# Optimization experiments

Hardware: AMD Instinct MI355X
Metric: run time of the kernel (lower is better)

## Reference

```python
"""Hybrid decoder layer: a macaron pair of half-step SwiGLU FFNs around a Griffin-style
gated parallel merge of two causal token mixers sharing one normalised input and one
combined input projection:
  (A) LongNet-style dilated sliding-window attention, three head groups with
      (window, dilation) = (128,1), (512,4), (2048,16), partial rotary (first quarter of
      each head, theta 500000), group outputs merged by their softmax denominators;
  (B) RWKV-7 time mixing (token shift, data-dependent decay, in-context learning rate,
      vector-valued delta-rule state update, per-head group norm, bonus term, output gate).
Each branch is projected to D_MODEL, multiplied by a per-channel sigmoid gate computed
from the normalised input, summed, and passed through one output projection.

Input  x: (BATCH, SEQ, D_MODEL) float32 residual stream (all other inputs are weights).
Output  : (BATCH, SEQ, D_MODEL), after DEPTH layers and a final RMSNorm.
"""
import jax
import jax.numpy as jnp
from jax import lax

D_MODEL = 1024
BATCH = 8
SEQ = 8192
DEPTH = 1

NORM_EPS = 1e-6
D_FF = 2816

ATTN_HEAD_DIM = 64
ATTN_HEADS_PER_GROUP = 4
ATTN_GROUPS = ((128, 1), (512, 4), (2048, 16))
N_ATTN_GROUPS = 3
ATTN_WIDTH = N_ATTN_GROUPS * ATTN_HEADS_PER_GROUP * ATTN_HEAD_DIM
ATTN_OUT_WIDTH = ATTN_HEADS_PER_GROUP * ATTN_HEAD_DIM
ROPE_THETA = 500000.0
ROPE_DIM = ATTN_HEAD_DIM // 4

RWKV_HEAD_DIM = 64
RWKV_WIDTH = D_MODEL
RWKV_HEADS = RWKV_WIDTH // RWKV_HEAD_DIM
DECAY_LORA = 64
ICLR_LORA = 64
GATE_LORA = 160
RWKV_GN_EPS = 64e-5
RWKV_STREAM = 3 * RWKV_WIDTH + DECAY_LORA + ICLR_LORA + GATE_LORA

IN_COLS = 3 * ATTN_WIDTH + RWKV_STREAM + 2 * D_MODEL


def rms_norm(x, gain):
    xf = x.astype(jnp.float32)
    y = xf * lax.rsqrt(jnp.mean(xf * xf, axis=-1, keepdims=True) + NORM_EPS)
    return (y * gain.astype(jnp.float32)).astype(x.dtype)


def swiglu(h, w_gate, w_up, w_down):
    return (jax.nn.silu(h @ w_gate) * (h @ w_up)) @ w_down


def partial_rope(x, positions):
    half = ROPE_DIM // 2
    inv_freq = jnp.power(ROPE_THETA, -jnp.arange(half, dtype=jnp.float32) * (2.0 / ROPE_DIM))
    ang = positions.astype(jnp.float32)[:, None] * inv_freq[None, :]
    cos = jnp.cos(ang)[None, :, None, :]
    sin = jnp.sin(ang)[None, :, None, :]
    xr = x[..., :ROPE_DIM].astype(jnp.float32)
    x1, x2 = xr[..., :half], xr[..., half:]
    rot = jnp.concatenate([x1 * cos - x2 * sin, x2 * cos + x1 * sin], axis=-1).astype(x.dtype)
    return jnp.concatenate([rot, x[..., ROPE_DIM:]], axis=-1)


def dilated_group(q, k, v, window, dilation):
    '''Causal dilated sliding window: query t attends t, t-d, ..., t-window.
    q, k, v: (B, S, H, Dh). Keys are gathered by stride: the sequence is split into
    `dilation` residue classes, each a subsequence where the pattern is a plain band of
    n = window // dilation previous elements plus self, swept in banded query blocks of n.
    Returns unnormalised output (B,S,H,Dh), row max (B,S,H), denominator (B,S,H), float32.'''
    B, S, H, Dh = q.shape
    n = window // dilation
    L = S // dilation
    nb = -(-L // n)
    Lp = nb * n

    def to_sub(t):
        t = t.reshape(B, L, dilation, H, Dh).transpose(0, 2, 3, 1, 4)
        t = jnp.pad(t, ((0, 0), (0, 0), (0, 0), (0, Lp - L), (0, 0)))
        return t.reshape(B, dilation, H, nb, n, Dh)

    def with_prev(t):
        prev = jnp.pad(t, ((0, 0), (0, 0), (0, 0), (1, 0), (0, 0), (0, 0)))[:, :, :, :-1]
        return jnp.concatenate([prev, t], axis=4)

    def from_sub(t):
        t = t.reshape(B, dilation, H, Lp, t.shape[-1])[:, :, :, :L]
        return t.transpose(0, 3, 1, 2, 4).reshape(B, S, H, t.shape[-1])

    qb = to_sub(q)
    kw = with_prev(to_sub(k))
    vw = with_prev(to_sub(v))
    s = jnp.einsum('brhiqd,brhikd->brhiqk', qb, kw, preferred_element_type=jnp.float32)
    qi = jnp.arange(n)[:, None]
    ki = jnp.arange(2 * n)[None, :]
    rel = qi + n - ki
    band = (rel >= 0) & (rel <= n)
    blk = jnp.arange(nb)[:, None, None]
    valid = band[None] & ((blk > 0) | (ki[None] >= n))
    s = jnp.where(valid, s, -jnp.inf)
    m = jnp.max(s, axis=-1)
    p = jnp.exp(s - m[..., None])
    l = jnp.sum(p, axis=-1)
    acc = jnp.einsum('brhiqk,brhikd->brhiqd', p, vw.astype(jnp.float32))
    return from_sub(acc), from_sub(m[..., None])[..., 0], from_sub(l[..., None])[..., 0]


def dilated_attention(qkv, positions):
    B, S, _ = qkv.shape
    G, Hg, Dh = N_ATTN_GROUPS, ATTN_HEADS_PER_GROUP, ATTN_HEAD_DIM
    q, k, v = jnp.split(qkv, 3, axis=-1)
    q = partial_rope(q.reshape(B, S, G * Hg, Dh), positions) * (Dh ** -0.5)
    k = partial_rope(k.reshape(B, S, G * Hg, Dh), positions)
    v = v.reshape(B, S, G * Hg, Dh)
    accs, ms, ls = [], [], []
    for g, (window, dilation) in enumerate(ATTN_GROUPS):
        sl = slice(g * Hg, (g + 1) * Hg)
        acc, m, l = dilated_group(q[:, :, sl], k[:, :, sl], v[:, :, sl], window, dilation)
        accs.append(acc)
        ms.append(m)
        ls.append(l)
    m_all = jnp.stack(ms)
    c = jnp.exp(m_all - jnp.max(m_all, axis=0))
    num = jnp.sum(c[..., None] * jnp.stack(accs), axis=0)
    den = jnp.sum(c * jnp.stack(ls), axis=0)
    out = (num / den[..., None]).astype(qkv.dtype)
    return out.reshape(B, S, Hg * Dh)


def token_shift(z, mu):
    prev = jnp.pad(z, ((0, 0), (1, 0), (0, 0)))[:, :-1]
    return z + (prev - z) * mu


def wkv7_scan(r, w, k, v, a, b):
    '''RWKV-7 recurrence per head, state S (B,H,Nv,Nk):
    S_t = S_{t-1} diag(w_t) + (S_{t-1} a_t) b_t^T + v_t k_t^T ;  y_t = S_t r_t.
    Inputs (B,S,H,N) float32; returns (B,S,H,N).'''
    B, S, H, N = r.shape

    def step(state, inp):
        r_t, w_t, k_t, v_t, a_t, b_t = inp
        sa = jnp.einsum('bhvk,bhk->bhv', state, a_t)
        state = (state * w_t[:, :, None, :] + sa[..., None] * b_t[:, :, None, :]
                 + v_t[..., None] * k_t[:, :, None, :])
        return state, jnp.einsum('bhvk,bhk->bhv', state, r_t)

    xs = tuple(jnp.moveaxis(t.astype(jnp.float32), 1, 0) for t in (r, w, k, v, a, b))
    _, ys = lax.scan(step, jnp.zeros((B, H, N, N), jnp.float32), xs)
    return jnp.moveaxis(ys, 0, 1)


def rwkv7_time_mix(z, w0, w2, a0, a2, g2, k_k, k_a, r_k, ln_w, ln_b, w_out):
    B, S, _ = z.shape
    RW, H, N = RWKV_WIDTH, RWKV_HEADS, RWKV_HEAD_DIM
    o1, o2, o3 = RW, 2 * RW, 3 * RW
    o4, o5 = o3 + DECAY_LORA, o3 + DECAY_LORA + ICLR_LORA
    r, k, v = z[..., :o1], z[..., o1:o2], z[..., o2:o3]
    zw, za, zg = z[..., o3:o4], z[..., o4:o5], z[..., o5:]
    logw = -jax.nn.softplus(-(w0 + jnp.tanh(zw) @ w2)) - 0.5
    decay = jnp.exp(-jnp.exp(logw.astype(jnp.float32)))
    a = jax.nn.sigmoid(a0 + za @ a2)
    g = jax.nn.sigmoid(zg) @ g2
    kk = (k * k_k).astype(jnp.float32).reshape(B, S, H, N)
    kk = kk / jnp.maximum(jnp.sqrt(jnp.sum(kk * kk, axis=-1, keepdims=True)), 1e-12)
    k = k * (1.0 + (a - 1.0) * k_a)
    rh = r.reshape(B, S, H, N).astype(jnp.float32)
    kh = k.reshape(B, S, H, N).astype(jnp.float32)
    vh = v.reshape(B, S, H, N).astype(jnp.float32)
    ah = a.reshape(B, S, H, N).astype(jnp.float32)
    y = wkv7_scan(rh, decay.reshape(B, S, H, N), kh, vh, -kk, kk * ah)
    mu = jnp.mean(y, axis=-1, keepdims=True)
    var = jnp.mean(jnp.square(y - mu), axis=-1, keepdims=True)
    yn = ((y - mu) * lax.rsqrt(var + RWKV_GN_EPS)).reshape(B, S, RW)
    yn = yn * ln_w.astype(jnp.float32) + ln_b.astype(jnp.float32)
    bonus = (jnp.sum(rh * kh * r_k.astype(jnp.float32), axis=-1, keepdims=True) * vh).reshape(B, S, RW)
    return ((yn + bonus) * g.astype(jnp.float32)).astype(z.dtype) @ w_out


def hybrid_mixer(h, positions, w_in, gate_bias, attn_w_up, rwkv_mu, rwkv_w0, rwkv_w2, rwkv_a0,
                 rwkv_a2, rwkv_g2, rwkv_k_k, rwkv_k_a, rwkv_r_k, rwkv_ln_w, rwkv_ln_b,
                 rwkv_w_out, w_o):
    proj = h @ w_in
    aw, rs = 3 * ATTN_WIDTH, RWKV_STREAM
    gates = jax.nn.sigmoid(proj[..., aw + rs:] + gate_bias)
    y_attn = dilated_attention(proj[..., :aw], positions) @ attn_w_up
    y_rwkv = rwkv7_time_mix(token_shift(proj[..., aw:aw + rs], rwkv_mu), rwkv_w0, rwkv_w2,
                            rwkv_a0, rwkv_a2, rwkv_g2, rwkv_k_k, rwkv_k_a, rwkv_r_k,
                            rwkv_ln_w, rwkv_ln_b, rwkv_w_out)
    merged = gates[..., :D_MODEL] * y_attn + gates[..., D_MODEL:] * y_rwkv
    return merged @ w_o


def setup_inputs(seed: int = 0) -> dict:
    key = jax.random.key(seed)
    ks = iter(jax.random.split(key, 40))
    f32 = jnp.float32

    def nrm(shape, scale):
        return jax.random.normal(next(ks), shape, f32) * scale

    def gain(shape):
        return 1.0 + 0.05 * jax.random.normal(next(ks), shape, f32)

    L, D, F = DEPTH, D_MODEL, D_FF
    RW, H, N = RWKV_WIDTH, RWKV_HEADS, RWKV_HEAD_DIM
    return {
        'x': nrm((BATCH, SEQ, D), 1.0),
        'ffn1_norm': gain((L, D)),
        'ffn1_w_gate': nrm((L, D, F), D ** -0.5),
        'ffn1_w_up': nrm((L, D, F), D ** -0.5),
        'ffn1_w_down': nrm((L, F, D), F ** -0.5),
        'mix_norm': gain((L, D)),
        'w_in': nrm((L, D, IN_COLS), D ** -0.5),
        'gate_bias': nrm((L, 2 * D), 0.1),
        'attn_w_up': nrm((L, ATTN_OUT_WIDTH, D), ATTN_OUT_WIDTH ** -0.5),
        'rwkv_mu': jax.random.uniform(next(ks), (L, RWKV_STREAM), f32),
        'rwkv_w0': jax.random.uniform(next(ks), (L, RW), f32, -6.0, -1.0),
        'rwkv_w2': nrm((L, DECAY_LORA, RW), 0.1 * DECAY_LORA ** -0.5),
        'rwkv_a0': nrm((L, RW), 0.1),
        'rwkv_a2': nrm((L, ICLR_LORA, RW), 0.1 * ICLR_LORA ** -0.5),
        'rwkv_g2': nrm((L, GATE_LORA, RW), GATE_LORA ** -0.5),
        'rwkv_k_k': 0.85 + 0.05 * jax.random.normal(next(ks), (L, RW), f32),
        'rwkv_k_a': gain((L, RW)),
        'rwkv_r_k': nrm((L, H, N), 0.1),
        'rwkv_ln_w': gain((L, RW)),
        'rwkv_ln_b': nrm((L, RW), 0.02),
        'rwkv_w_out': nrm((L, RW, D), RW ** -0.5),
        'w_o': nrm((L, D, D), D ** -0.5),
        'ffn2_norm': gain((L, D)),
        'ffn2_w_gate': nrm((L, D, F), D ** -0.5),
        'ffn2_w_up': nrm((L, D, F), D ** -0.5),
        'ffn2_w_down': nrm((L, F, D), F ** -0.5),
        'final_norm': gain((D,)),
    }


def reference(x, ffn1_norm, ffn1_w_gate, ffn1_w_up, ffn1_w_down, mix_norm, w_in, gate_bias,
              attn_w_up, rwkv_mu, rwkv_w0, rwkv_w2, rwkv_a0, rwkv_a2, rwkv_g2, rwkv_k_k,
              rwkv_k_a, rwkv_r_k, rwkv_ln_w, rwkv_ln_b, rwkv_w_out, w_o, ffn2_norm,
              ffn2_w_gate, ffn2_w_up, ffn2_w_down, final_norm):
    positions = jnp.arange(x.shape[1], dtype=jnp.int32)
    for layer in range(DEPTH):
        x = x + 0.5 * swiglu(rms_norm(x, ffn1_norm[layer]), ffn1_w_gate[layer],
                             ffn1_w_up[layer], ffn1_w_down[layer])
        x = x + hybrid_mixer(rms_norm(x, mix_norm[layer]), positions, w_in[layer],
                             gate_bias[layer], attn_w_up[layer], rwkv_mu[layer],
                             rwkv_w0[layer], rwkv_w2[layer], rwkv_a0[layer], rwkv_a2[layer],
                             rwkv_g2[layer], rwkv_k_k[layer], rwkv_k_a[layer],
                             rwkv_r_k[layer], rwkv_ln_w[layer], rwkv_ln_b[layer],
                             rwkv_w_out[layer], w_o[layer])
        x = x + 0.5 * swiglu(rms_norm(x, ffn2_norm[layer]), ffn2_w_gate[layer],
                             ffn2_w_up[layer], ffn2_w_down[layer])
    return rms_norm(x, final_norm)
```

## Files before the change

kernel.hip:

```cpp
#include <hip/hip_runtime.h>
#include <hip/hip_cooperative_groups.h>
#include <cstdio>
#include <cstdint>
namespace cg = cooperative_groups;

#ifndef MK_MULTI
#define MK_MULTI 0
#endif
#ifndef ATT_REP
#define ATT_REP 1
#endif
#ifndef PROBE_MASK
#define PROBE_MASK 0u
#endif

namespace pg8 {
#define PG8_LAS __attribute__((address_space(3)))
typedef unsigned short bf16_t;
typedef short bf16x8 __attribute__((ext_vector_type(8)));
typedef float f32x4 __attribute__((ext_vector_type(4)));
typedef unsigned u32x4 __attribute__((ext_vector_type(4)));
constexpr int BM = 256, BK = 64, HALF = 128, HTB = HALF * BK * 2, STAGE_BYTES = 8 * HTB, NXCD = 8, WGM = 8;

__host__ __device__ __forceinline__ int lds_byte(int r, int c) { const int st = (r >> 4) * 2 + (c >> 5), rr = r & 15, cc = c & 31, ob = rr * 64 + cc * 2; return st * 1024 + (ob ^ (((ob >> 9) & 1) << 5)); }
__host__ __device__ __forceinline__ void stage_rc(int b, int& R, int& C) { const int st = b / 1024, sb = b % 1024, swz = sb ^ (((sb >> 9) & 1) << 5); R = (st >> 1) * 16 + swz / 64; C = (st & 1) * 32 + (swz % 64) / 2; }
__host__ __device__ __forceinline__ int perm32(int rho) { const int n = rho >> 4, i = rho & 15; return 8 * (i >> 2) + 4 * n + (i & 3); }

struct Unit { int pm, pn; };
struct Gemm { const bf16_t* A; const bf16_t* Bt; int M, N, K, lda, ldb; };

struct StaticOrder {
    int nM, nN, nwg, G, c;
    __host__ __device__ void init(int M, int N, int G_, int c_) { nM = M / BM; nN = N / BM; nwg = nM * nN; G = G_; c = c_; }
    __host__ __device__ bool next(int i, Unit& u) const {
        const long L = (long)i * G + c; if (L >= nwg) return false;
        int wgid = (int)L; { const int q = nwg / NXCD, r = nwg % NXCD, xcd = wgid % NXCD, off = wgid / NXCD; wgid = (xcd < r ? xcd * (q + 1) : r * (q + 1) + (xcd - r) * q) + off; }
        const int nig = WGM * nN, gid = wgid / nig, fm = gid * WGM, gsz = (nM - fm) < WGM ? (nM - fm) : WGM;
        u.pm = fm + ((wgid % nig) % gsz); u.pn = (wgid % nig) / gsz; return true;
    }
};

__device__ __forceinline__ unsigned cvt_pk_bf16(float lo, float hi) { unsigned r; asm volatile("v_cvt_pk_bf16_f32 %0, %1, %2" : "=v"(r) : "v"(lo), "v"(hi)); return r; }

template <class Op> struct EpiOp {
    Op op;
    __device__ __forceinline__ void operator()(const f32x4 (&acc)[2][2][4][2], const Unit& u, int wr, int wc, int fr, int fq) const {
#pragma unroll
        for (int ai = 0; ai < 2; ++ai)
#pragma unroll
            for (int m = 0; m < 4; ++m) {
                const int row = u.pm * BM + ai * HALF + wr * 64 + m * 16 + fr;
                op(acc[ai][0][m][0], acc[ai][0][m][1], acc[ai][1][m][0], acc[ai][1][m][1], row, u.pn, wc, fq);
            }
    }
};

template <class Epi, class Sched>
__device__ __forceinline__ void gemm_phase(PG8_LAS unsigned char* lds, const Gemm g, const Sched& S, const Epi& E) {
    int tid_ = threadIdx.x; asm volatile("" : "+v"(tid_));
    const int tid = tid_, wid = __builtin_amdgcn_readfirstlane(tid >> 6), lane = tid & 63, wr = wid >> 2, wc = wid & 3, fr = lane & 15, fq = lane >> 4;
    const int K = g.K, nt = K / BK;
    unsigned voffA[2], voffB[2];
#pragma unroll
    for (int i = 0; i < 2; ++i) { int R, C; stage_rc(tid * 16 + i * 8192, R, C); const int Rb = (R & ~31) + perm32(R & 31);
        voffA[i] = (unsigned)(R * g.lda + C) * 2u; voffB[i] = (unsigned)(Rb * g.ldb + C) * 2u; }
    const size_t kstep = (size_t)(BK * 2);
    const size_t hstepA = (size_t)HALF * g.lda * 2, hstepB = (size_t)HALF * g.ldb * 2;
    const size_t tstepA = 2 * hstepA, tstepB = 2 * hstepB;
    const unsigned ldsw = (unsigned)wid * 1024u;
    const int aoff = lds_byte(wr * 64 + fr, fq * 8), boff = lds_byte(wc * 32 + fr, fq * 8);
#define PG8_SA(b, h) (((b) * 2 + (h)) * HTB)
#define PG8_SB(b, h) ((4 + (b) * 2 + (h)) * HTB)
#define PG8_STAGE(bufoff, gbase, voff) do { _Pragma("unroll") for (int _i = 0; _i < 2; ++_i) \
        __builtin_amdgcn_global_load_lds((const unsigned*)((const char*)(gbase) + (voff)[_i]), (PG8_LAS unsigned*)(lds + (bufoff) + ldsw + _i * 8192), 16, 0, 0); } while (0)
#define PG8_LDA(dst, b, h) do { _Pragma("unroll") for (int m = 0; m < 4; ++m) _Pragma("unroll") for (int k = 0; k < 2; ++k) dst[m][k] = *(const PG8_LAS bf16x8*)(lds + PG8_SA(b, h) + aoff + m * 2048 + k * 1024); } while (0)
#define PG8_LDB(dst, b, h) do { _Pragma("unroll") for (int n = 0; n < 2; ++n) _Pragma("unroll") for (int k = 0; k < 2; ++k) dst[n][k] = *(const PG8_LAS bf16x8*)(lds + PG8_SB(b, h) + boff + n * 2048 + k * 1024); } while (0)
#define PG8_MMA(ai, bj, At, Bt) do { __builtin_amdgcn_s_setprio(1); _Pragma("unroll") for (int m = 0; m < 4; ++m) _Pragma("unroll") for (int n = 0; n < 2; ++n) _Pragma("unroll") for (int k = 0; k < 2; ++k) \
        acc[ai][bj][m][n] = __builtin_amdgcn_mfma_f32_16x16x32_bf16(Bt[n][k], At[m][k], acc[ai][bj][m][n], 0, 0, 0); __builtin_amdgcn_s_setprio(0); } while (0)
#define PG8_WAIT_V(n) asm volatile("s_waitcnt vmcnt(" #n ")" ::: "memory")
#define PG8_WAIT_L(n) asm volatile("s_waitcnt lgkmcnt(" #n ")" ::: "memory")
#define PG8_BAR __builtin_amdgcn_s_barrier()
#define PG8_SCHED __builtin_amdgcn_sched_barrier(0)
    Unit cur, nxt; int ui = 0;
    if (!S.next(0, cur)) return;
    f32x4 acc[2][2][4][2];
#pragma unroll
    for (int a = 0; a < 2; ++a)
#pragma unroll
        for (int b = 0; b < 2; ++b)
#pragma unroll
            for (int m = 0; m < 4; ++m)
#pragma unroll
                for (int n = 0; n < 2; ++n) acc[a][b][m][n] = (f32x4){0.f, 0.f, 0.f, 0.f};
    bf16x8 At[4][2], B0[2][2], B1[2][2];
    const char* cA = (const char*)g.A + (size_t)cur.pm * tstepA; const char* cB = (const char*)g.Bt + (size_t)cur.pn * tstepB;
    PG8_STAGE(PG8_SB(0, 0), cB, voffB); PG8_STAGE(PG8_SB(0, 1), cB + hstepB, voffB); PG8_STAGE(PG8_SA(0, 0), cA, voffA); PG8_STAGE(PG8_SA(0, 1), cA + hstepA, voffA);
    if (wr == 1) PG8_BAR;
    PG8_WAIT_V(2); PG8_BAR;
    PG8_STAGE(PG8_SB(1, 0), cB + kstep, voffB); PG8_STAGE(PG8_SA(1, 0), cA + kstep, voffA); PG8_STAGE(PG8_SB(1, 1), cB + hstepB + kstep, voffB);
    PG8_WAIT_V(6); PG8_BAR;
    for (;;) {
        const bool has_next = S.next(ui + 1, nxt);
        const char* nA = has_next ? (const char*)g.A + (size_t)nxt.pm * tstepA : cA; const char* nB = has_next ? (const char*)g.Bt + (size_t)nxt.pn * tstepB : cB;
        for (int t = 0; t < nt; t += 2) {
            const bool last = (t == nt - 2);
            const char* a1 = cA + (size_t)(t + 1) * kstep;
            const char* a2 = last ? nA : cA + (size_t)(t + 2) * kstep; const char* b2 = last ? nB : cB + (size_t)(t + 2) * kstep;
            const char* a3 = a2 + kstep; const char* b3 = b2 + kstep;
            PG8_LDB(B0, 0, 0); PG8_LDB(B1, 0, 1); PG8_SCHED; PG8_LDA(At, 0, 0); PG8_STAGE(PG8_SA(1, 1), a1 + hstepA, voffA);
            PG8_WAIT_V(8); PG8_WAIT_L(0); PG8_BAR; PG8_MMA(0, 0, At, B0); PG8_MMA(0, 1, At, B1); PG8_BAR; PG8_SCHED;
            PG8_LDA(At, 0, 1); PG8_STAGE(PG8_SB(0, 0), b2, voffB); PG8_STAGE(PG8_SB(0, 1), b2 + hstepB, voffB); PG8_STAGE(PG8_SA(0, 0), a2, voffA);
            PG8_WAIT_V(8); PG8_WAIT_L(0); PG8_BAR; PG8_MMA(1, 0, At, B0); PG8_MMA(1, 1, At, B1); PG8_BAR; PG8_SCHED;
            PG8_LDB(B0, 1, 0); PG8_LDB(B1, 1, 1); PG8_SCHED; PG8_LDA(At, 1, 0); PG8_STAGE(PG8_SA(0, 1), a2 + hstepA, voffA);
            PG8_WAIT_V(8); PG8_WAIT_L(0); PG8_BAR; PG8_MMA(0, 0, At, B0); PG8_MMA(0, 1, At, B1); PG8_BAR; PG8_SCHED;
            PG8_LDA(At, 1, 1); PG8_STAGE(PG8_SB(1, 0), b3, voffB); PG8_STAGE(PG8_SB(1, 1), b3 + hstepB, voffB); PG8_STAGE(PG8_SA(1, 0), a3, voffA);
            PG8_WAIT_V(8); PG8_WAIT_L(0); PG8_BAR; PG8_MMA(1, 0, At, B0); PG8_MMA(1, 1, At, B1); PG8_BAR; PG8_SCHED;
        }
        if (wr == 0) PG8_BAR;
        E(acc, cur, wr, wc, fr, fq);
        if (!has_next) break;
#pragma unroll
        for (int a = 0; a < 2; ++a)
#pragma unroll
            for (int b = 0; b < 2; ++b)
#pragma unroll
                for (int m = 0; m < 4; ++m)
#pragma unroll
                    for (int n = 0; n < 2; ++n) acc[a][b][m][n] = (f32x4){0.f, 0.f, 0.f, 0.f};
        cur = nxt; cA = nA; cB = nB; ++ui;
        if (wr == 1) PG8_BAR;
    }
    PG8_WAIT_V(0);
    PG8_BAR;
#undef PG8_SA
#undef PG8_SB
#undef PG8_STAGE
#undef PG8_LDA
#undef PG8_LDB
#undef PG8_MMA
#undef PG8_WAIT_V
#undef PG8_WAIT_L
#undef PG8_BAR
#undef PG8_SCHED
}
}

using pg8::bf16_t; using pg8::f32x4; using pg8::u32x4; using pg8::bf16x8;
typedef unsigned u32x2 __attribute__((ext_vector_type(2)));
#define LAS __attribute__((address_space(3)))

constexpr int BATCH = 8, SEQ = 8192, D = 1024, FF = 2816, M = BATCH * SEQ;
constexpr int AW = 768, RS = 3360, INC = 7712;
constexpr int LAW = 384;
constexpr int NWAVES = 8, NT = 512;
constexpr float NORM_EPS = 1e-6f, GN_EPS = 64e-5f;

constexpr size_t MiB = 1u << 20;
constexpr size_t WS_WGU1 = 1 * MiB;
constexpr size_t WS_WD1 = WS_WGU1 + 11 * MiB;
constexpr size_t WS_WGU2 = WS_WD1 + 5 * MiB + MiB / 2;
constexpr size_t WS_WD2 = WS_WGU2 + 11 * MiB;
constexpr size_t WS_WIN = WS_WD2 + 5 * MiB + MiB / 2;
constexpr size_t WS_WUP = WS_WIN + 15 * MiB + MiB / 2;
constexpr size_t WS_WOUT = WS_WUP + MiB / 2;
constexpr size_t WS_WO = WS_WOUT + 2 * MiB;
constexpr size_t WS_LW = WS_WO + 2 * MiB;
constexpr size_t WS_LA2 = WS_LW + MiB / 4;
constexpr size_t WS_LG = WS_LA2 + MiB / 4;
constexpr size_t WS_ROPE = WS_LG + MiB / 2;
static_assert(WS_ROPE + MiB / 2 <= 56 * MiB, "weights region");
constexpr size_t WS_LA = 56 * MiB;
constexpr size_t WS_HALO = 104 * MiB;
constexpr size_t WS_HALOLA = 104 * MiB;
constexpr size_t WS_BC = 111 * MiB;
constexpr size_t WS_LSE = 115 * MiB;
constexpr size_t WS_BRKR = 118 * MiB;
constexpr size_t CH = 128 * MiB;
constexpr size_t WS_C0 = 128 * MiB;
#define WS_C(i) (WS_C0 + (size_t)(i) * CH)
constexpr size_t WS_END = 1024 * MiB;
constexpr int LDS_BYTES = 147456;

__device__ __forceinline__ float bf2f(unsigned short h) { return __uint_as_float(((unsigned)h) << 16); }
__device__ __forceinline__ float bflo(unsigned w) { return __uint_as_float(w << 16); }
__device__ __forceinline__ float bfhi(unsigned w) { return __uint_as_float(w & 0xffff0000u); }
__device__ __forceinline__ unsigned pk2(float lo, float hi) { return pg8::cvt_pk_bf16(lo, hi); }
__device__ __forceinline__ void unpack8(const u32x4 w, float (&f)[8]) { f[0] = bflo(w.x); f[1] = bfhi(w.x); f[2] = bflo(w.y); f[3] = bfhi(w.y); f[4] = bflo(w.z); f[5] = bfhi(w.z); f[6] = bflo(w.w); f[7] = bfhi(w.w); }
__device__ __forceinline__ u32x4 pack8(const float (&f)[8]) { u32x4 w; w.x = pk2(f[0], f[1]); w.y = pk2(f[2], f[3]); w.z = pk2(f[4], f[5]); w.w = pk2(f[6], f[7]); return w; }
__device__ __forceinline__ float sigm(float x) { return __builtin_amdgcn_rcpf(1.f + __expf(-x)); }
__device__ __forceinline__ float wave_sum(float v) {
#pragma unroll
    for (int o = 1; o < 64; o <<= 1) v += __shfl_xor(v, o);
    return v;
}

struct OpGateUp {
    bf16_t* H;
    __device__ __forceinline__ void operator()(const f32x4 g0, const f32x4 g1, const f32x4 u0, const f32x4 u1, int row, int pn, int wc, int fq) const {
        const int col = pn * 128 + wc * 32 + 8 * fq; float o[8];
#pragma unroll
        for (int i = 0; i < 4; ++i) { o[i] = g0[i] * sigm(g0[i]) * u0[i]; o[4 + i] = g1[i] * sigm(g1[i]) * u1[i]; }
        *(u32x4*)(H + (size_t)row * FF + col) = pack8(o);
    }
};
struct OpStoreBf16 {
    bf16_t* O; int ld; float scale;
    __device__ __forceinline__ void operator()(const f32x4 a0, const f32x4 a1, const f32x4 b0, const f32x4 b1, int row, int pn, int wc, int fq) const {
        const int col = pn * 256 + wc * 32 + 8 * fq; float o[8];
#pragma unroll
        for (int i = 0; i < 4; ++i) { o[i] = a0[i] * scale; o[4 + i] = a1[i] * scale; }
        *(u32x4*)(O + (size_t)row * ld + col) = pack8(o);
#pragma unroll
        for (int i = 0; i < 4; ++i) { o[i] = b0[i] * scale; o[4 + i] = b1[i] * scale; }
        *(u32x4*)(O + (size_t)row * ld + col + 128) = pack8(o);
    }
};
struct OpRes {
    const float* base; const bf16_t* dlt; float* out; float scale;
    __device__ __forceinline__ void half(const f32x4 a0, const f32x4 a1, size_t off) const {
        f32x4 r0 = a0 * scale, r1 = a1 * scale;
        if (base) { r0 += *(const f32x4*)(base + off); r1 += *(const f32x4*)(base + off + 4); }
        if (dlt) { float d[8]; unpack8(*(const u32x4*)(dlt + off), d); r0 += (f32x4){d[0], d[1], d[2], d[3]}; r1 += (f32x4){d[4], d[5], d[6], d[7]}; }
        *(f32x4*)(out + off) = r0; *(f32x4*)(out + off + 4) = r1;
    }
    __device__ __forceinline__ void operator()(const f32x4 a0, const f32x4 a1, const f32x4 b0, const f32x4 b1, int row, int pn, int wc, int fq) const {
        const size_t off = (size_t)row * D + pn * 256 + wc * 32 + 8 * fq;
        half(a0, a1, off); half(b0, b1, off + 128);
    }
};
struct OpAttnQKV {
    bf16_t* q; bf16_t* k; bf16_t* v; const float* rope;
    __device__ __forceinline__ void half(const f32x4 a0, const f32x4 a1, bf16_t* dst, int row, int wc, int fq, int which) const {
        float o[8];
#pragma unroll
        for (int i = 0; i < 4; ++i) { o[i] = a0[i]; o[4 + i] = a1[i]; }
        if (which < 2 && (wc & 1) == 0) {
            float p[8];
#pragma unroll
            for (int i = 0; i < 8; ++i) p[i] = __shfl_xor(o[i], 16);
            if (fq < 2) {
                const float* cs = rope + (size_t)(row & (SEQ - 1)) * 16;
                const f32x4 c0 = *(const f32x4*)(cs), c1 = *(const f32x4*)(cs + 4), s0 = *(const f32x4*)(cs + 8), s1 = *(const f32x4*)(cs + 12);
                const float sg = fq == 0 ? -1.f : 1.f;
#pragma unroll
                for (int i = 0; i < 4; ++i) { o[i] = o[i] * c0[i] + sg * p[i] * s0[i]; o[4 + i] = o[4 + i] * c1[i] + sg * p[4 + i] * s1[i]; }
            }
        }
        if (which == 0) {
#pragma unroll
            for (int i = 0; i < 8; ++i) o[i] *= 0.125f;
        }
        *(u32x4*)dst = pack8(o);
    }
    __device__ __forceinline__ void operator()(const f32x4 a0, const f32x4 a1, const f32x4 b0, const f32x4 b1, int row, int pn, int wc, int fq) const {
        const int which = pn / 3, col = (pn - which * 3) * 256 + wc * 32 + 8 * fq;
        bf16_t* base = q + (size_t)which * (CH / 2) + (size_t)row * AW + col;
        half(a0, a1, base, row, wc, fq, which); half(b0, b1, base + 128, row, wc, fq, which);
    }
};
struct OpRwkvZ {
    bf16_t* r; bf16_t* k; bf16_t* v; bf16_t* la; bf16_t* halo; bf16_t* halola;
    __device__ __forceinline__ void operator()(const f32x4 a0, const f32x4 a1, const f32x4 b0, const f32x4 b1, int row, int pn, int wc, int fq) const {
        float o0[8], o1[8];
#pragma unroll
        for (int i = 0; i < 4; ++i) { o0[i] = a0[i]; o0[4 + i] = a1[i]; o1[i] = b0[i]; o1[4 + i] = b1[i]; }
        const u32x4 w0 = pack8(o0), w1 = pack8(o1);
        const bool hrow = (row & 31) == 31;
        if (pn < 12) {
            const int s = pn >> 2, col = (pn & 3) * 256 + wc * 32 + 8 * fq;
            bf16_t* dst = r + (size_t)s * (CH / 2) + (size_t)row * D + col;
            *(u32x4*)dst = w0; *(u32x4*)(dst + 128) = w1;
        } else {
            const int col = (pn - 12) * 256 + wc * 32 + 8 * fq;
            if (col < 288) { *(u32x4*)(la + (size_t)row * LAW + col) = w0; if (hrow) *(u32x4*)(halola + (size_t)(row >> 5) * LAW + col) = w0; }
            if (col + 128 < 288) { *(u32x4*)(la + (size_t)row * LAW + col + 128) = w1; if (hrow) *(u32x4*)(halola + (size_t)(row >> 5) * LAW + col + 128) = w1; }
        }
    }
};
struct OpGates {
    bf16_t* ga; bf16_t* gr; const float* bias;
    __device__ __forceinline__ void operator()(const f32x4 a0, const f32x4 a1, const f32x4 b0, const f32x4 b1, int row, int pn, int wc, int fq) const {
        const int s = pn >> 2, col = (pn & 3) * 256 + wc * 32 + 8 * fq; const float* bp = bias + s * 1024 + col;
        bf16_t* dst = ga + (size_t)s * (CH / 2) + (size_t)row * D + col; float o[8];
        { const f32x4 c0 = *(const f32x4*)bp, c1 = *(const f32x4*)(bp + 4);
#pragma unroll
          for (int i = 0; i < 4; ++i) { o[i] = sigm(a0[i] + c0[i]); o[4 + i] = sigm(a1[i] + c1[i]); }
          *(u32x4*)dst = pack8(o); }
        { const f32x4 c0 = *(const f32x4*)(bp + 128), c1 = *(const f32x4*)(bp + 132);
#pragma unroll
          for (int i = 0; i < 4; ++i) { o[i] = sigm(b0[i] + c0[i]); o[4 + i] = sigm(b1[i] + c1[i]); }
          *(u32x4*)(dst + 128) = pack8(o); }
    }
};
template <int MODE> struct OpLora {
    bf16_t* O; const float* p0;
    __device__ __forceinline__ float f(float x) const { const float s = sigm(x); return MODE == 0 ? 1.f - __expf(-0.60653065971f * s) : s; }
    __device__ __forceinline__ void operator()(const f32x4 a0, const f32x4 a1, const f32x4 b0, const f32x4 b1, int row, int pn, int wc, int fq) const {
        const int col = pn * 256 + wc * 32 + 8 * fq; const float* bp = p0 + col; bf16_t* dst = O + (size_t)row * D + col; float o[8];
        { const f32x4 c0 = *(const f32x4*)bp, c1 = *(const f32x4*)(bp + 4);
#pragma unroll
          for (int i = 0; i < 4; ++i) { o[i] = f(a0[i] + c0[i]); o[4 + i] = f(a1[i] + c1[i]); }
          *(u32x4*)dst = pack8(o); }
        { const f32x4 c0 = *(const f32x4*)(bp + 128), c1 = *(const f32x4*)(bp + 132);
#pragma unroll
          for (int i = 0; i < 4; ++i) { o[i] = f(b0[i] + c0[i]); o[4 + i] = f(b1[i] + c1[i]); }
          *(u32x4*)(dst + 128) = pack8(o); }
    }
};
struct OpMerge {
    const bf16_t* ga; const bf16_t* ya; const bf16_t* gr; bf16_t* out;
    __device__ __forceinline__ void half(const f32x4 a0, const f32x4 a1, size_t off) const {
        float A[8], Y[8], R[8], o[8]; unpack8(*(const u32x4*)(ga + off), A); unpack8(*(const u32x4*)(ya + off), Y); unpack8(*(const u32x4*)(gr + off), R);
#pragma unroll
        for (int i = 0; i < 4; ++i) { o[i] = A[i] * Y[i] + R[i] * a0[i]; o[4 + i] = A[4 + i] * Y[4 + i] + R[4 + i] * a1[i]; }
        *(u32x4*)(out + off) = pack8(o);
    }
    __device__ __forceinline__ void operator()(const f32x4 a0, const f32x4 a1, const f32x4 b0, const f32x4 b1, int row, int pn, int wc, int fq) const {
        const size_t off = (size_t)row * D + pn * 256 + wc * 32 + 8 * fq;
        half(a0, a1, off); half(b0, b1, off + 128);
    }
};

struct Args {
    const float* in[27]; float* out; unsigned char* ws; int ph_lo, ph_hi;
};
enum { I_X = 0, I_F1N, I_F1G, I_F1U, I_F1D, I_MN, I_WIN, I_GB, I_AUP, I_MU, I_W0, I_W2, I_A0, I_A2, I_G2, I_KK, I_KA, I_RK, I_LNW, I_LNB, I_WOUT, I_WO, I_F2N, I_F2G, I_F2U, I_F2D, I_FN };

__device__ __forceinline__ void tr_job(const float* W0, const float* W1, int ldw, int Ksrc, bf16_t* WT, int ldt, int nrows, int mode, int coff, int climit,
                                       float* scr, int gw, int NGW, int lane) {
    const int nblk = nrows / 64, nitems = (ldt / 64) * nblk;
    for (int it = gw; it < nitems; it += NGW) {
        const int kb = it / nblk, nb = it % nblk, k0 = 64 * kb;
        const float* Wh[2]; int ch[2]; bool vh[2];
#pragma unroll
        for (int hh = 0; hh < 2; ++hh) {
            const int nb32 = 2 * nb + hh;
            if (mode == 0) { ch[hh] = coff + 32 * nb32; vh[hh] = ch[hh] < climit; Wh[hh] = W0; }
            else { const int tile = nb32 >> 3, j0 = (nb32 & 7) * 32; Wh[hh] = j0 < 128 ? W0 : W1; ch[hh] = tile * 128 + (j0 & 127); vh[hh] = true; }
        }
        const int r4 = lane >> 4, pc = lane & 15, hsel = pc >> 3;
        const float* Wsel = hsel ? Wh[1] : Wh[0]; const int csel = (hsel ? ch[1] : ch[0]) + (pc & 7) * 4; const bool vsel = hsel ? vh[1] : vh[0];
        f32x4 v[16];
#pragma unroll
        for (int i = 0; i < 16; ++i) { const int k = k0 + 4 * i + r4; v[i] = (vsel && k < Ksrc) ? *(const f32x4*)(Wsel + (size_t)k * ldw + csel) : (f32x4){0.f, 0.f, 0.f, 0.f}; }
#pragma unroll
        for (int i = 0; i < 16; ++i) { float* d = scr + (4 * i + r4) * 65 + pc * 4; d[0] = v[i].x; d[1] = v[i].y; d[2] = v[i].z; d[3] = v[i].w; }
        __builtin_amdgcn_s_waitcnt(0); asm volatile("" ::: "memory");
        const int c = lane & 7;
#pragma unroll
        for (int j = 0; j < 8; ++j) { const int n = (lane >> 3) + 8 * j; const float* sp = scr + (8 * c) * 65 + n;
            u32x4 o; o.x = pk2(sp[0 * 65], sp[1 * 65]); o.y = pk2(sp[2 * 65], sp[3 * 65]); o.z = pk2(sp[4 * 65], sp[5 * 65]); o.w = pk2(sp[6 * 65], sp[7 * 65]);
            *(u32x4*)(WT + (size_t)(64 * nb + n) * ldt + k0 + 8 * c) = o; }
        __builtin_amdgcn_s_waitcnt(0); asm volatile("" ::: "memory");
    }
}
__device__ __forceinline__ void norm_row(const float* xrow, const bf16_t* drow, const float* gain, bf16_t* orow, float* frow, int lane) {
    f32x4 v[4]; float s = 0.f;
#pragma unroll
    for (int j = 0; j < 4; ++j) {
        v[j] = *((const f32x4*)xrow + lane + 64 * j);
        if (drow) { const u32x2 w = *((const u32x2*)drow + lane + 64 * j); v[j] += (f32x4){bflo(w.x), bfhi(w.x), bflo(w.y), bfhi(w.y)}; }
        s += (v[j].x * v[j].x + v[j].y * v[j].y) + (v[j].z * v[j].z + v[j].w * v[j].w);
    }
    const float inv = rsqrtf(wave_sum(s) * (1.f / D) + NORM_EPS);
#pragma unroll
    for (int j = 0; j < 4; ++j) {
        const f32x4 gn = *((const f32x4*)gain + lane + 64 * j); const f32x4 o = v[j] * inv * gn;
        if (orow) { u32x2 w; w.x = pk2(o.x, o.y); w.y = pk2(o.z, o.w); *((u32x2*)orow + lane + 64 * j) = w; }
        else *((f32x4*)frow + lane + 64 * j) = o;
    }
}

struct AttnUnit { int b, h, g, hg, d, r, i; };
__device__ __forceinline__ AttnUnit attn_decode(int u) {
    AttnUnit a; const int rb = u & 63, bh = u >> 6; a.h = bh % 12; a.b = bh / 12; a.g = a.h >> 2; a.hg = a.h & 3;
    const int dsh = 2 * a.g, nb = 64 >> dsh; a.d = 1 << dsh; a.r = rb / nb; a.i = rb % nb; return a;
}
__device__ __forceinline__ void attn_phase(unsigned char* lds, const bf16_t* Q, const bf16_t* K, const bf16_t* V, bf16_t* Og, float* lse, int G, int bid) {
    bf16_t* Ks = (bf16_t*)lds;
    bf16_t* Vt = (bf16_t*)(lds + 36864);
    int tid_ = threadIdx.x; asm volatile("" : "+v"(tid_));
    const int tid = tid_, w = tid >> 6, lane = tid & 63, fr = lane & 15, fq = lane >> 4;
    constexpr int NU = ATT_REP * BATCH * 12 * 64;
    u32x4 kreg[4], vreg[4];
#define ATT_LOADKV(uu) do { const AttnUnit n_ = attn_decode((uu) % (BATCH * 12 * 64)); const size_t br_ = (size_t)n_.b * SEQ; \
        _Pragma("unroll") for (int c_ = 0; c_ < 4; ++c_) { const int p_ = tid + 512 * c_; \
            { const int key_ = p_ >> 3, seg_ = p_ & 7, l_ = 128 * (n_.i - 1) + key_; kreg[c_] = (u32x4){0u, 0u, 0u, 0u}; \
              if (l_ >= 0) kreg[c_] = *(const u32x4*)(K + (br_ + (size_t)l_ * n_.d + n_.r) * AW + n_.h * 64 + seg_ * 8); } \
            { const int seg_ = p_ >> 8, key_ = p_ & 255, l_ = 128 * (n_.i - 1) + key_; vreg[c_] = (u32x4){0u, 0u, 0u, 0u}; \
              if (l_ >= 0) vreg[c_] = *(const u32x4*)(V + (br_ + (size_t)l_ * n_.d + n_.r) * AW + n_.h * 64 + seg_ * 8); } } } while (0)
    if (bid < NU) ATT_LOADKV(bid);
    for (int u_ = bid; u_ < NU; u_ += G) {
        const AttnUnit U = attn_decode(u_ % (BATCH * 12 * 64));
        const int h = U.h, g = U.g, hg = U.hg, d = U.d, r = U.r, i = U.i;
        const size_t brow = (size_t)U.b * SEQ;
        __syncthreads();
#pragma unroll
        for (int c = 0; c < 4; ++c) {
            const int p = tid + 512 * c;
            *(u32x4*)(Ks + (p >> 3) * 72 + (p & 7) * 8) = kreg[c];
            const u32x4 val = vreg[c];
            bf16_t* vp = Vt + ((p >> 8) * 8) * 264 + (p & 255);
            vp[0 * 264] = (bf16_t)(val.x & 0xffffu); vp[1 * 264] = (bf16_t)(val.x >> 16); vp[2 * 264] = (bf16_t)(val.y & 0xffffu); vp[3 * 264] = (bf16_t)(val.y >> 16);
            vp[4 * 264] = (bf16_t)(val.z & 0xffffu); vp[5 * 264] = (bf16_t)(val.z >> 16); vp[6 * 264] = (bf16_t)(val.w & 0xffffu); vp[7 * 264] = (bf16_t)(val.w >> 16);
        }
        const size_t rowq = brow + (size_t)(128 * i + 16 * w + fr) * d + r;
        bf16x8 qf[2];
#pragma unroll
        for (int ks = 0; ks < 2; ++ks) qf[ks] = *(const bf16x8*)(Q + rowq * AW + h * 64 + ks * 32 + fq * 8);
        if (u_ + G < NU) ATT_LOADKV(u_ + G);
        __syncthreads();
        f32x4 s[10];
#pragma unroll
        for (int tt = 0; tt < 10; ++tt) {
            const int T = w + tt, Tc = T < 16 ? T : 15;
            const bf16x8 k0 = *(const bf16x8*)(Ks + (16 * Tc + fr) * 72 + fq * 8), k1 = *(const bf16x8*)(Ks + (16 * Tc + fr) * 72 + 32 + fq * 8);
            f32x4 a = (f32x4){0.f, 0.f, 0.f, 0.f};
            a = __builtin_amdgcn_mfma_f32_16x16x32_bf16(k0, qf[0], a, 0, 0, 0);
            a = __builtin_amdgcn_mfma_f32_16x16x32_bf16(k1, qf[1], a, 0, 0, 0);
            s[tt] = a;
        }
        const int qi = 16 * w + fr; float mx = -INFINITY;
#pragma unroll
        for (int tt = 0; tt < 10; ++tt)
#pragma unroll
            for (int e = 0; e < 4; ++e) {
                const int ki = 16 * (w + tt) + 4 * fq + e;
                const bool valid = (ki >= qi) && (ki <= qi + 128) && (ki < 256) && (i > 0 || ki >= 128);
                s[tt][e] = valid ? s[tt][e] : -INFINITY; mx = fmaxf(mx, s[tt][e]);
            }
        mx = fmaxf(mx, __shfl_xor(mx, 16)); mx = fmaxf(mx, __shfl_xor(mx, 32));
        float l = 0.f;
#pragma unroll
        for (int tt = 0; tt < 10; ++tt)
#pragma unroll
            for (int e = 0; e < 4; ++e) { const float p = __expf(s[tt][e] - mx); s[tt][e] = p; l += p; }
        l += __shfl_xor(l, 16); l += __shfl_xor(l, 32);
        f32x4 o[4];
#pragma unroll
        for (int dt = 0; dt < 4; ++dt) o[dt] = (f32x4){0.f, 0.f, 0.f, 0.f};
#pragma unroll
        for (int s2 = 0; s2 < 5; ++s2) {
            const int T0 = w + 2 * s2, T1 = T0 + 1, T0c = T0 < 16 ? T0 : 15, T1c = T1 < 16 ? T1 : 15;
            union { bf16x8 v; unsigned u[4]; } pf;
            pf.u[0] = pk2(s[2 * s2][0], s[2 * s2][1]); pf.u[1] = pk2(s[2 * s2][2], s[2 * s2][3]);
            pf.u[2] = pk2(s[2 * s2 + 1][0], s[2 * s2 + 1][1]); pf.u[3] = pk2(s[2 * s2 + 1][2], s[2 * s2 + 1][3]);
#pragma unroll
            for (int dt = 0; dt < 4; ++dt) {
                union { bf16x8 v; u32x2 h[2]; } vf;
                vf.h[0] = *(const u32x2*)(Vt + (16 * dt + fr) * 264 + 16 * T0c + 4 * fq);
                vf.h[1] = *(const u32x2*)(Vt + (16 * dt + fr) * 264 + 16 * T1c + 4 * fq);
                o[dt] = __builtin_amdgcn_mfma_f32_16x16x32_bf16(vf.v, pf.v, o[dt], 0, 0, 0);
            }
        }
        const float il = 1.f / l;
        bf16_t* op = Og + ((size_t)g * M + rowq) * 256 + hg * 64 + 4 * fq;
#pragma unroll
        for (int dt = 0; dt < 4; ++dt) { u32x2 wv; wv.x = pk2(o[dt][0] * il, o[dt][1] * il); wv.y = pk2(o[dt][2] * il, o[dt][3] * il); *(u32x2*)(op + 16 * dt) = wv; }
        if (fq == 0) lse[((size_t)g * M + rowq) * 4 + hg] = mx + __logf(l);
    }
    __syncthreads();
}

template <int CTRL> __device__ __forceinline__ float dpp_f(float x) { return __builtin_bit_cast(float, __builtin_amdgcn_update_dpp(0, __builtin_bit_cast(int, x), CTRL, 0xf, 0xf, true)); }
__device__ __forceinline__ float row16_sum(float x) { x += dpp_f<0x128>(x); x += dpp_f<0x124>(x); x += dpp_f<0x122>(x); x += dpp_f<0x121>(x); return x; }
constexpr int TC = 32;
constexpr int SC_BUF = TC * 5 * 64 * 4;
constexpr int SC_V = TC * 32 * 4;
typedef float f32x2 __attribute__((ext_vector_type(2)));
struct ScanOps { f32x4 a0, a1, q0, q1, w0, w1, b0, b1, k0, k1; f32x2 bk; float v; };
__device__ __forceinline__ void scan_phase(unsigned char* lds, const bf16_t* Rz, const bf16_t* Wm, const bf16_t* Kz, const bf16_t* Vz, const bf16_t* Aa, const float* mu, const float* pkk, const float* pka, const float* prk, float* BCo, bf16_t* Y, int G, int bid) {
    int tid_ = threadIdx.x; asm volatile("" : "+v"(tid_));
    const int tid = tid_, w = __builtin_amdgcn_readfirstlane(tid >> 6), lane = tid & 63, kq = lane & 15, rw = lane >> 4;
    float* const kb0 = (float*)lds; float* const vb0 = (float*)(lds + 2 * SC_BUF); float* const yb0 = (float*)(lds + 2 * SC_BUF + 2 * SC_V);
    float* const bb0 = (float*)(lds + 2 * SC_BUF + 4 * SC_V);
#define KB(bi) (kb0 + (bi) * (SC_BUF / 4))
#define VB(bi) (vb0 + (bi) * (SC_V / 4))
#define YB(bi) (yb0 + (bi) * (SC_V / 4))
#define BB(bi) (bb0 + (bi) * (TC * 2))
    constexpr int NCH = SEQ / TC;
    for (int u = bid; u < BATCH * 16 * 2; u += G) {
        const int half = u & 1, h = (u >> 1) & 15, b = u >> 5;
        const size_t row0 = (size_t)b * SEQ;
        __syncthreads();
        if (w >= 4) {
            const int ht = tid - 256, st = ht >> 3, sg = ht & 7;
            const size_t goff = (row0 + st) * D + h * 64 + sg * 8;
            const int lo = st * 320 + sg * 8;
            const bool hv = ht < 128;
            const size_t voff = (row0 + (ht >> 2)) * D + h * 64 + half * 32 + (ht & 3) * 8; const int lov = (ht >> 2) * 32 + (ht & 3) * 8;
            bf16_t* yo = Y + voff;
            float mur[8], muk[8], muv[8], kkp[8], kap[8], rkp[8];
#pragma unroll
            for (int i = 0; i < 8; ++i) { const int cc = h * 64 + sg * 8 + i; mur[i] = mu[cc]; muk[i] = mu[1024 + cc]; kkp[i] = pkk[cc]; kap[i] = pka[cc]; rkp[i] = prk[cc];
                muv[i] = mu[2048 + h * 64 + half * 32 + (ht & 3) * 8 + i]; }
            struct HReg { u32x4 rc, rp, kc, kp, om, aa, vc, vp; };
            HReg P, Q; P.vc = (u32x4){0u, 0u, 0u, 0u}; P.vp = P.vc; Q.vc = P.vc; Q.vp = P.vc;
            const u32x4 z4 = (u32x4){0u, 0u, 0u, 0u};
#define SC_ISSUE(X, c) do { const size_t o_ = (size_t)(c) * TC * D; const bool first_ = ((c) == 0 && st == 0); \
                X.rc = *(const u32x4*)(Rz + goff + o_); X.kc = *(const u32x4*)(Kz + goff + o_); X.om = *(const u32x4*)(Wm + goff + o_); X.aa = *(const u32x4*)(Aa + goff + o_); \
                X.rp = first_ ? z4 : *(const u32x4*)(Rz + goff + o_ - D); X.kp = first_ ? z4 : *(const u32x4*)(Kz + goff + o_ - D); \
                if (hv) { X.vc = *(const u32x4*)(Vz + voff + o_); X.vp = ((c) == 0 && ht < 4) ? z4 : *(const u32x4*)(Vz + voff + o_ - D); } } while (0)
#define SC_ST8(dst, f) do { *(f32x4*)(dst) = (f32x4){f[0], f[1], f[2], f[3]}; *(f32x4*)((dst) + 4) = (f32x4){f[4], f[5], f[6], f[7]}; } while (0)
#define SC_COMMIT(X, bi, c) do { float rc_[8], rp_[8], kc_[8], kp_[8], om_[8], av_[8]; float* kb_ = KB(bi) + lo; \
                unpack8(X.rc, rc_); unpack8(X.rp, rp_); unpack8(X.kc, kc_); unpack8(X.kp, kp_); unpack8(X.om, om_); unpack8(X.aa, av_); \
                float kk_[8], ko_[8], bo_[8], wr_[8]; float ss_ = 0.f, bs_ = 0.f, sbr_ = 0.f, skr_ = 0.f; \
                _Pragma("unroll") for (int i_ = 0; i_ < 8; ++i_) { const float r_ = rc_[i_] + (rp_[i_] - rc_[i_]) * mur[i_]; const float kz_ = kc_[i_] + (kp_[i_] - kc_[i_]) * muk[i_]; \
                    kk_[i_] = kz_ * kkp[i_]; ss_ += kk_[i_] * kk_[i_]; ko_[i_] = kz_ * (1.f + (av_[i_] - 1.f) * kap[i_]); bs_ += r_ * ko_[i_] * rkp[i_]; skr_ += ko_[i_] * r_; \
                    om_[i_] = 1.f - om_[i_]; wr_[i_] = om_[i_] * r_; rc_[i_] = r_; } \
                ss_ += __shfl_xor(ss_, 1); ss_ += __shfl_xor(ss_, 2); ss_ += __shfl_xor(ss_, 4); \
                const float inv_ = 1.f / fmaxf(sqrtf(ss_), 1e-12f); \
                _Pragma("unroll") for (int i_ = 0; i_ < 8; ++i_) { const float k2_ = kk_[i_] * inv_; bo_[i_] = k2_ * av_[i_]; sbr_ += bo_[i_] * rc_[i_]; kk_[i_] = -k2_; } \
                bs_ += __shfl_xor(bs_, 1); bs_ += __shfl_xor(bs_, 2); bs_ += __shfl_xor(bs_, 4); \
                sbr_ += __shfl_xor(sbr_, 1); sbr_ += __shfl_xor(sbr_, 2); sbr_ += __shfl_xor(sbr_, 4); \
                skr_ += __shfl_xor(skr_, 1); skr_ += __shfl_xor(skr_, 2); skr_ += __shfl_xor(skr_, 4); \
                SC_ST8(kb_, kk_); SC_ST8(kb_ + 64, wr_); SC_ST8(kb_ + 128, om_); SC_ST8(kb_ + 192, bo_); SC_ST8(kb_ + 256, ko_); \
                if (sg == 0) { *(f32x2*)(BB(bi) + st * 2) = (f32x2){sbr_, skr_}; if (half == 0) BCo[(row0 + (size_t)(c) * TC + st) * 16 + h] = bs_; } \
                if (hv) { float vc_[8], vp_[8]; unpack8(X.vc, vc_); unpack8(X.vp, vp_); _Pragma("unroll") for (int i_ = 0; i_ < 8; ++i_) vc_[i_] += (vp_[i_] - vc_[i_]) * muv[i_]; float* d_ = VB(bi) + lov; SC_ST8(d_, vc_); } } while (0)
#define SC_YOUT(c) do { if (hv) { const float* yp_ = YB((c) & 1) + lov; const f32x4 y0_ = *(const f32x4*)yp_, y1_ = *(const f32x4*)(yp_ + 4); \
                u32x4 o_; o_.x = pk2(y0_.x, y0_.y); o_.y = pk2(y0_.z, y0_.w); o_.z = pk2(y1_.x, y1_.y); o_.w = pk2(y1_.z, y1_.w); *(u32x4*)(yo + (size_t)(c) * TC * D) = o_; } } while (0)
            SC_ISSUE(P, 0); SC_ISSUE(Q, 1); SC_COMMIT(P, 0, 0);
            __syncthreads();
            for (int c = 0; c < NCH; c += 2) {
                if (c + 2 < NCH) SC_ISSUE(P, c + 2);
                if (c > 0) SC_YOUT(c - 1);
                SC_COMMIT(Q, 1, c + 1);
                __syncthreads();
                if (c + 3 < NCH) SC_ISSUE(Q, c + 3);
                SC_YOUT(c);
                if (c + 2 < NCH) SC_COMMIT(P, 0, c + 2);
                __syncthreads();
            }
            SC_YOUT(NCH - 1);
        } else {
            const int kq8 = lane & 7, rowA = w * 8 + (lane >> 3);
            __syncthreads();
            f32x2 S0 = (f32x2){0.f, 0.f}, S1 = S0, S2 = S0, S3 = S0;
            for (int c = 0; c < NCH; ++c) {
                const int bi = c & 1;
                const float* kbp = KB(bi) + kq8 * 8; const float* vbp = VB(bi) + rowA; const float* bbp = BB(bi); float* ybp = YB(bi) + rowA;
#define SC_LOAD(dst, t) do { const float* q_ = kbp + (t) * 320; dst.a0 = *(const f32x4*)q_; dst.a1 = *(const f32x4*)(q_ + 4); dst.q0 = *(const f32x4*)(q_ + 64); dst.q1 = *(const f32x4*)(q_ + 68); \
                dst.w0 = *(const f32x4*)(q_ + 128); dst.w1 = *(const f32x4*)(q_ + 132); dst.b0 = *(const f32x4*)(q_ + 192); dst.b1 = *(const f32x4*)(q_ + 196); dst.k0 = *(const f32x4*)(q_ + 256); dst.k1 = *(const f32x4*)(q_ + 260); \
                dst.v = vbp[(t) * 32]; dst.bk = *(const f32x2*)(bbp + (t) * 2); } while (0)
#define LO2(V_) ((f32x2){(V_).x, (V_).y})
#define HI2(V_) ((f32x2){(V_).z, (V_).w})
                ScanOps o0, o1, o2; SC_LOAD(o0, 0); SC_LOAD(o1, 1);
                float yr = 0.f;
#pragma unroll
                for (int t = 0; t < TC; ++t) {
                    if (t + 2 < TC) SC_LOAD(o2, t + 2);
                    f32x2 pa = S0 * LO2(o0.a0), py = S0 * LO2(o0.q0);
                    pa = __builtin_elementwise_fma(S1, HI2(o0.a0), pa); py = __builtin_elementwise_fma(S1, HI2(o0.q0), py);
                    pa = __builtin_elementwise_fma(S2, LO2(o0.a1), pa); py = __builtin_elementwise_fma(S2, LO2(o0.q1), py);
                    pa = __builtin_elementwise_fma(S3, HI2(o0.a1), pa); py = __builtin_elementwise_fma(S3, HI2(o0.q1), py);
                    float sa = pa.x + pa.y, ys = py.x + py.y;
                    sa += dpp_f<0x141>(sa); ys += dpp_f<0x141>(ys);
                    sa += dpp_f<0xB1>(sa); ys += dpp_f<0xB1>(ys);
                    sa += dpp_f<0x4E>(sa); ys += dpp_f<0x4E>(ys);
                    const f32x2 sa2 = (f32x2){sa, sa}, v2 = (f32x2){o0.v, o0.v};
                    f32x2 t0 = LO2(o0.k0) * v2, t1 = HI2(o0.k0) * v2, t2 = LO2(o0.k1) * v2, t3 = HI2(o0.k1) * v2;
                    t0 = __builtin_elementwise_fma(LO2(o0.b0), sa2, t0); t1 = __builtin_elementwise_fma(HI2(o0.b0), sa2, t1);
                    t2 = __builtin_elementwise_fma(LO2(o0.b1), sa2, t2); t3 = __builtin_elementwise_fma(HI2(o0.b1), sa2, t3);
                    S0 = __builtin_elementwise_fma(S0, LO2(o0.w0), t0); S1 = __builtin_elementwise_fma(S1, HI2(o0.w0), t1);
                    S2 = __builtin_elementwise_fma(S2, LO2(o0.w1), t2); S3 = __builtin_elementwise_fma(S3, HI2(o0.w1), t3);
                    const float y = ys + sa * o0.bk.x + o0.v * o0.bk.y;
                    yr = (kq8 == (t & 7)) ? y : yr;
                    if ((t & 7) == 7) ybp[(t - 7 + kq8) * 32] = yr;
                    o0 = o1; o1 = o2;
                }
                __syncthreads();
            }
        }
    }
    __syncthreads();
}

#define RLX_AGENT __ATOMIC_RELAXED, __HIP_MEMORY_SCOPE_AGENT
#define XB_TMO      128
#define XB_XCNT(j)  (256  + 64 * (j))
#define XB_XSUB(j)  (1280 + 64 * (j))
#define XB_XGEN(j)  (2304 + 64 * (j))
#define XB_TOP      3328
#define XB_TOPGEN   3392
#define XCD_BAR_WORDS 3456
#define XB_SPIN_CAP (1u << 18)

__device__ __forceinline__ unsigned xb_ld(unsigned* p)              { return __hip_atomic_load(p, __ATOMIC_RELAXED, __HIP_MEMORY_SCOPE_AGENT); }
__device__ __forceinline__ unsigned xb_add(unsigned* p, unsigned v) { return __hip_atomic_fetch_add(p, v, __ATOMIC_RELAXED, __HIP_MEMORY_SCOPE_AGENT); }
__device__ __forceinline__ unsigned xb_xcc_id() { return (unsigned)__builtin_amdgcn_s_getreg((3 << 11) | 20) & 0xFu; }
#define XB_SPIN(cond, bar) do { unsigned _sp = 0; while (cond) { __builtin_amdgcn_s_sleep(1); \
    if ((++_sp & 255u) == 0u) { if (xb_ld(&(bar)[XB_TMO])) break; if (_sp > XB_SPIN_CAP) { atomicAdd(&(bar)[XB_TMO], 1u); break; } } } } while (0)

struct XcdBarrier {
    unsigned* bar; unsigned x;
    volatile LAS unsigned* st;
};

__device__ __forceinline__ XcdBarrier xcd_barrier_post(unsigned* bar, volatile LAS unsigned* st) {
    XcdBarrier b; b.bar = bar; b.x = xb_xcc_id(); b.st = st;
    if (threadIdx.x == 0) (void)xb_add(&bar[XB_XCNT(b.x)], 1u);
    return b;
}
__device__ __forceinline__ void xcd_barrier_complete(unsigned* bar, unsigned x, unsigned& nloc, unsigned& nx) {
    const unsigned G = gridDim.x * gridDim.y * gridDim.z;
    unsigned sum, cnt, mine, sp = 0u;
    for (;;) {
        sum = 0u; cnt = 0u; mine = 0u;
#pragma unroll
        for (unsigned j = 0; j < 16; ++j) { const unsigned c = xb_ld(&bar[XB_XCNT(j)]); sum += c; cnt += (c > 0u) ? 1u : 0u; mine = (j == x) ? c : mine; }
        if (sum == G) break;
        __builtin_amdgcn_s_sleep(1);
        if ((++sp & 255u) == 0u) { if (xb_ld(&bar[XB_TMO])) break; if (sp > XB_SPIN_CAP) { atomicAdd(&bar[XB_TMO], 1u); break; } }
    }
    nloc = mine > 0u ? mine : 1u; nx = cnt > 0u ? cnt : 1u;
}

__device__ __forceinline__ void xcd_barrier(const XcdBarrier& b) {
    asm volatile("s_waitcnt vmcnt(0)" ::: "memory");
    __syncthreads();
    if (threadIdx.x == 0) {
        unsigned* bar = b.bar;
        __builtin_amdgcn_s_waitcnt(0);
        unsigned nloc = b.st[0], nx = b.st[1];
        if (nloc == 0u) { xcd_barrier_complete(bar, b.x, nloc, nx); b.st[0] = nloc; b.st[1] = nx; }
        const unsigned old = xb_add(&bar[XB_XSUB(b.x)], 1u);
        const unsigned gen = old / nloc;
        if (old + 1u == (gen + 1u) * nloc) {
            __builtin_amdgcn_fence(__ATOMIC_RELEASE, "agent");
            asm volatile("s_waitcnt vmcnt(0)" ::: "memory");
            const unsigned og = xb_add(&bar[XB_TOP], 1u);
            const unsigned tg = og / nx;
            if (og + 1u == (tg + 1u) * nx) xb_add(&bar[XB_TOPGEN], 1u);
            else XB_SPIN(xb_ld(&bar[XB_TOPGEN]) == tg, bar);
            __builtin_amdgcn_fence(__ATOMIC_ACQUIRE, "agent");
            xb_add(&bar[XB_XGEN(b.x)], 1u);
            asm volatile("s_waitcnt vmcnt(0)" ::: "memory");
        } else {
            XB_SPIN(xb_ld(&bar[XB_XGEN(b.x)]) == gen, bar);
            __builtin_amdgcn_fence(__ATOMIC_ACQUIRE, "agent");
            asm volatile("s_waitcnt vmcnt(0)" ::: "memory");
        }
    }
    __syncthreads();
}


__global__ void __launch_bounds__(NT, 2) mk_fwd(Args args) {
    extern __shared__ __attribute__((aligned(16))) unsigned char lds[];
    const int G = gridDim.x, bid = blockIdx.x, NGW = G * NWAVES;
    PG8_LAS unsigned char* glds = (PG8_LAS unsigned char*)lds;
    typedef const __attribute__((address_space(4))) Args* ArgP;
#define PH_ARGS() ArgP ap = (ArgP)__builtin_amdgcn_kernarg_segment_ptr(); asm volatile("" : "+s"(ap)); unsigned char* const ws = ap->ws; (void)ws; \
    int tid = threadIdx.x; asm volatile("" : "+v"(tid)); const int lane = tid & 63, wave = __builtin_amdgcn_readfirstlane(tid >> 6), gw = bid * NWAVES + wave; (void)lane; (void)gw
#define INP(i) (ap->in[i])
#define WB(off) ((bf16_t*)(ws + (off)))
#define CB(i) ((bf16_t*)(ws + WS_C(i)))
#define D1P ((bf16_t*)ap->out)
#define YSP ((bf16_t*)((unsigned char*)ap->out + CH))
#define X2P ((float*)(ws + WS_C(2)))
#define ATTOP (CB(0) + (size_t)3 * M * 256)
#if MK_MULTI
    const int lo = args.ph_lo, hi = args.ph_hi; int ph = 0;
#define SEAM() do { ++ph; } while (0)
#define SEAM0() SEAM()
#define IN() (lo <= ph && ph < hi)
#else
    cg::grid_group grid = cg::this_grid();
    unsigned* const barw = (unsigned*)args.ws;
    volatile LAS unsigned* const bst = (volatile LAS unsigned*)((LAS unsigned char*)lds + LDS_BYTES - 64);
    if (threadIdx.x < 2) bst[threadIdx.x] = 0u;
    if (bid == 0) for (int i = threadIdx.x; i < XCD_BAR_WORDS; i += NT) barw[i] = 0u;
    __syncthreads();
    XcdBarrier xbar; xbar.bar = barw; xbar.x = 0; xbar.st = bst;
#define SEAM0() do { __threadfence(); grid.sync(); xbar = xcd_barrier_post(barw, bst); } while (0)
#define SEAM() do { xcd_barrier(xbar); } while (0)
#define IN() true
#endif
#define PHASE(p) for (int rep_ = 0; IN() && rep_ < 1 + (int)((PROBE_MASK >> (p)) & 1u); ++rep_)

    PHASE(0) {
        PH_ARGS();
        float* scr = (float*)(lds + wave * 16896);
        tr_job(INP(I_F1G), INP(I_F1U), FF, D, WB(WS_WGU1), D, 2 * FF, 1, 0, 0, scr, gw, NGW, lane);
        tr_job(INP(I_F1D), nullptr, D, FF, WB(WS_WD1), FF, D, 0, 0, D, scr, gw, NGW, lane);
        tr_job(INP(I_F2G), INP(I_F2U), FF, D, WB(WS_WGU2), D, 2 * FF, 1, 0, 0, scr, gw, NGW, lane);
        tr_job(INP(I_F2D), nullptr, D, FF, WB(WS_WD2), FF, D, 0, 0, D, scr, gw, NGW, lane);
        tr_job(INP(I_WIN), nullptr, INC, D, WB(WS_WIN), D, 5888, 0, 0, 5664, scr, gw, NGW, lane);
        tr_job(INP(I_WIN), nullptr, INC, D, WB(WS_WIN) + (size_t)5888 * D, D, 2048, 0, 5664, INC, scr, gw, NGW, lane);
        tr_job(INP(I_AUP), nullptr, D, 256, WB(WS_WUP), 256, D, 0, 0, D, scr, gw, NGW, lane);
        tr_job(INP(I_WOUT), nullptr, D, D, WB(WS_WOUT), D, D, 0, 0, D, scr, gw, NGW, lane);
        tr_job(INP(I_WO), nullptr, D, D, WB(WS_WO), D, D, 0, 0, D, scr, gw, NGW, lane);
        tr_job(INP(I_W2), nullptr, D, 64, WB(WS_LW), 128, D, 0, 0, D, scr, gw, NGW, lane);
        tr_job(INP(I_A2), nullptr, D, 64, WB(WS_LA2), 128, D, 0, 0, D, scr, gw, NGW, lane);
        tr_job(INP(I_G2), nullptr, D, 160, WB(WS_LG), 256, D, 0, 0, D, scr, gw, NGW, lane);
        for (int i = bid * NT + tid; i < SEQ * 8; i += G * NT) {
            const int pos = i >> 3, j = i & 7;
            const float invf = powf(500000.0f, -(float)j * 0.125f);
            const float ang = (float)pos * invf;
            double rev = (double)ang * 0.15915494309189535; rev -= rint(rev);
            const float rf = (float)rev;
            ((float*)(ws + WS_ROPE))[pos * 16 + j] = __builtin_amdgcn_cosf(rf); ((float*)(ws + WS_ROPE))[pos * 16 + 8 + j] = __builtin_amdgcn_sinf(rf);
        }
        for (int m = gw; m < M; m += NGW) norm_row(INP(I_X) + (size_t)m * D, nullptr, INP(I_F1N), CB(0) + (size_t)m * D, nullptr, lane);
    }
    SEAM0();
    PHASE(1) {
        PH_ARGS();
        pg8::Gemm g{CB(0), WB(WS_WGU1), M, 2 * FF, D, D, D}; pg8::StaticOrder S; S.init(M, 2 * FF, G, bid);
        pg8::EpiOp<OpGateUp> E{{CB(1)}};
        pg8::gemm_phase(glds, g, S, E);
    }
    SEAM();
    PHASE(2) {
        PH_ARGS();
        pg8::Gemm g{CB(1), WB(WS_WD1), M, D, FF, FF, FF}; pg8::StaticOrder S; S.init(M, D, G, bid);
        pg8::EpiOp<OpStoreBf16> E{{D1P, D, 0.5f}};
        pg8::gemm_phase(glds, g, S, E);
    }
    SEAM();
    PHASE(3) {
        PH_ARGS();
        for (int m = gw; m < M; m += NGW) norm_row(INP(I_X) + (size_t)m * D, D1P + (size_t)m * D, INP(I_MN), CB(0) + (size_t)m * D, nullptr, lane);
    }
    SEAM();
    PHASE(4) {
        PH_ARGS();
        { pg8::Gemm g{CB(0), WB(WS_WIN), M, 2304, D, D, D}; pg8::StaticOrder S; S.init(M, 2304, G, bid);
          pg8::EpiOp<OpAttnQKV> E{{CB(1), CB(2), CB(3), ((float*)(ws + WS_ROPE))}};
          pg8::gemm_phase(glds, g, S, E); }
        { pg8::Gemm g{CB(0), WB(WS_WIN) + (size_t)2304 * D, M, 3584, D, D, D}; pg8::StaticOrder S; S.init(M, 3584, G, bid);
          pg8::EpiOp<OpRwkvZ> E{{CB(4), CB(5), CB(6), WB(WS_LA), WB(WS_HALO), WB(WS_HALOLA)}};
          pg8::gemm_phase(glds, g, S, E); }
    }
    SEAM();
    PHASE(5) { PH_ARGS(); attn_phase(lds, CB(1), CB(2), CB(3), CB(0), (float*)(ws + WS_LSE), G, bid); }
    SEAM();
    PHASE(6) {
        PH_ARGS();
        const float* mu = INP(I_MU) + 3072;
        for (int grp = gw; grp < M / 32; grp += NGW) {
            if (lane < 48) {
                const int c0 = lane * 8; bf16_t* base = WB(WS_LA) + (size_t)grp * 32 * LAW + c0;
                if (lane >= 36) { for (int rr = 0; rr < 32; ++rr) *(u32x4*)(base + (size_t)rr * LAW) = (u32x4){0u, 0u, 0u, 0u}; }
                else {
                    float mv[8];
#pragma unroll
                    for (int i = 0; i < 8; ++i) mv[i] = mu[c0 + i];
                    float prev[8];
                    if ((grp & 255) == 0) {
#pragma unroll
                        for (int i = 0; i < 8; ++i) prev[i] = 0.f; }
                    else unpack8(*(const u32x4*)(WB(WS_HALOLA) + (size_t)(grp - 1) * LAW + c0), prev);
                    for (int r8 = 0; r8 < 32; r8 += 8) {
                        u32x4 raw[8];
#pragma unroll
                        for (int j = 0; j < 8; ++j) raw[j] = *(const u32x4*)(base + (size_t)(r8 + j) * LAW);
#pragma unroll
                        for (int j = 0; j < 8; ++j) {
                            float cur[8], o[8]; unpack8(raw[j], cur);
#pragma unroll
                            for (int i = 0; i < 8; ++i) { const float z = cur[i] + (prev[i] - cur[i]) * mv[i];
                                o[i] = c0 < 64 ? (1.f - 2.f * __builtin_amdgcn_rcpf(1.f + __expf(2.f * z))) : (c0 < 128 ? z : sigm(z)); prev[i] = cur[i]; }
                            *(u32x4*)(base + (size_t)(r8 + j) * LAW) = pack8(o);
                        }
                    }
                }
            }
        }
        for (int it = gw; it < M / 2; it += NGW) {
            const int row = it * 2 + (lane >> 5), pc = lane & 31, hg = pc >> 3;
            const float l0 = ((float*)(ws + WS_LSE))[((size_t)0 * M + row) * 4 + hg], l1 = ((float*)(ws + WS_LSE))[((size_t)1 * M + row) * 4 + hg], l2 = ((float*)(ws + WS_LSE))[((size_t)2 * M + row) * 4 + hg];
            const float mx = fmaxf(l0, fmaxf(l1, l2)); float w0 = __expf(l0 - mx), w1 = __expf(l1 - mx), w2 = __expf(l2 - mx);
            const float iw = 1.f / (w0 + w1 + w2); w0 *= iw; w1 *= iw; w2 *= iw;
            float a[8], bb[8], c[8], o[8];
            unpack8(*(const u32x4*)(CB(0) + ((size_t)0 * M + row) * 256 + pc * 8), a); unpack8(*(const u32x4*)(CB(0) + ((size_t)1 * M + row) * 256 + pc * 8), bb);
            unpack8(*(const u32x4*)(CB(0) + ((size_t)2 * M + row) * 256 + pc * 8), c);
#pragma unroll
            for (int i = 0; i < 8; ++i) o[i] = w0 * a[i] + w1 * bb[i] + w2 * c[i];
            *(u32x4*)(ATTOP + (size_t)row * 256 + pc * 8) = pack8(o);
        }
    }
    SEAM();
    PHASE(7) {
        PH_ARGS();
        { pg8::Gemm g{WB(WS_LA), WB(WS_LW), M, D, 128, LAW, 128}; pg8::StaticOrder S; S.init(M, D, G, bid);
          pg8::EpiOp<OpLora<0>> E{{CB(1), INP(I_W0)}};
          pg8::gemm_phase(glds, g, S, E); }
        { pg8::Gemm g{WB(WS_LA) + 64, WB(WS_LA2), M, D, 128, LAW, 128}; pg8::StaticOrder S; S.init(M, D, G, bid);
          pg8::EpiOp<OpLora<1>> E{{CB(3), INP(I_A0)}};
          pg8::gemm_phase(glds, g, S, E); }
    }
    SEAM();
    PHASE(9) { PH_ARGS(); scan_phase(lds, CB(4), CB(1), CB(5), CB(6), CB(3), INP(I_MU), INP(I_KK), INP(I_KA), INP(I_RK), (float*)(ws + WS_BC), YSP, G, bid); }
    SEAM();
    PHASE(10) {
        PH_ARGS();
        { pg8::Gemm g{WB(WS_LA) + 128, WB(WS_LG), M, D, 256, LAW, 256}; pg8::StaticOrder S; S.init(M, D, G, bid);
          pg8::EpiOp<OpStoreBf16> E{{CB(1), D, 1.0f}};
          pg8::gemm_phase(glds, g, S, E); }
        for (int m = gw; m < M; m += NGW) norm_row(INP(I_X) + (size_t)m * D, D1P + (size_t)m * D, INP(I_MN), CB(2) + (size_t)m * D, nullptr, lane);
    }
    SEAM();
    PHASE(11) {
        PH_ARGS();
        const int r8 = lane >> 3, seg = lane & 7;
        for (int it = gw; it < (M / 8) * 16; it += NGW) {
            const int h = it & 15; const size_t row = (size_t)(it >> 4) * 8 + r8; const int c0 = h * 64 + seg * 8; const size_t off = row * D + c0;
            float yv[8], vv[8], gv[8], o[8];
            unpack8(*(const u32x4*)(YSP + off), yv); unpack8(*(const u32x4*)(CB(6) + off), vv); unpack8(*(const u32x4*)(CB(1) + off), gv);
            { float vp[8]; const u32x4 z4 = (u32x4){0u, 0u, 0u, 0u}; unpack8((row & (SEQ - 1)) == 0 ? z4 : *(const u32x4*)(CB(6) + off - D), vp);
#pragma unroll
              for (int i = 0; i < 8; ++i) vv[i] += (vp[i] - vv[i]) * INP(I_MU)[2048 + c0 + i]; }
            const float bc = ((float*)(ws + WS_BC))[row * 16 + h];
            float s = 0.f;
#pragma unroll
            for (int i = 0; i < 8; ++i) s += yv[i];
            s += __shfl_xor(s, 1); s += __shfl_xor(s, 2); s += __shfl_xor(s, 4);
            const float mean = s * (1.f / 64.f); float q = 0.f;
#pragma unroll
            for (int i = 0; i < 8; ++i) { yv[i] -= mean; q += yv[i] * yv[i]; }
            q += __shfl_xor(q, 1); q += __shfl_xor(q, 2); q += __shfl_xor(q, 4);
            const float rstd = rsqrtf(q * (1.f / 64.f) + GN_EPS);
#pragma unroll
            for (int i = 0; i < 8; ++i) o[i] = (yv[i] * rstd * INP(I_LNW)[c0 + i] + INP(I_LNB)[c0 + i] + bc * vv[i]) * gv[i];
            *(u32x4*)(CB(3) + off) = pack8(o);
        }
    }
    SEAM();
    PHASE(12) {
        PH_ARGS();
        { pg8::Gemm g{CB(2), WB(WS_WIN) + (size_t)5888 * D, M, 2048, D, D, D}; pg8::StaticOrder S; S.init(M, 2048, G, bid);
          pg8::EpiOp<OpGates> E{{CB(4), CB(5), INP(I_GB)}};
          pg8::gemm_phase(glds, g, S, E); }
        { pg8::Gemm g{ATTOP, WB(WS_WUP), M, D, 256, 256, 256}; pg8::StaticOrder S; S.init(M, D, G, bid);
          pg8::EpiOp<OpStoreBf16> E{{CB(6), D, 1.0f}};
          pg8::gemm_phase(glds, g, S, E); }
    }
    SEAM();
    PHASE(13) {
        PH_ARGS();
        pg8::Gemm g{CB(3), WB(WS_WOUT), M, D, D, D, D}; pg8::StaticOrder S; S.init(M, D, G, bid);
        pg8::EpiOp<OpMerge> E{{CB(4), CB(6), CB(5), CB(1)}};
        pg8::gemm_phase(glds, g, S, E);
    }
    SEAM();
    PHASE(14) {
        PH_ARGS();
        pg8::Gemm g{CB(1), WB(WS_WO), M, D, D, D, D}; pg8::StaticOrder S; S.init(M, D, G, bid);
        pg8::EpiOp<OpRes> E{{INP(I_X), D1P, X2P, 1.0f}};
        pg8::gemm_phase(glds, g, S, E);
    }
    SEAM();
    PHASE(15) {
        PH_ARGS();
        for (int m = gw; m < M; m += NGW) norm_row(X2P + (size_t)m * D, nullptr, INP(I_F2N), CB(0) + (size_t)m * D, nullptr, lane);
    }
    SEAM();
    PHASE(16) {
        PH_ARGS();
        pg8::Gemm g{CB(0), WB(WS_WGU2), M, 2 * FF, D, D, D}; pg8::StaticOrder S; S.init(M, 2 * FF, G, bid);
        pg8::EpiOp<OpGateUp> E{{CB(4)}};
        pg8::gemm_phase(glds, g, S, E);
    }
    SEAM();
    PHASE(17) {
        PH_ARGS();
        pg8::Gemm g{CB(4), WB(WS_WD2), M, D, FF, FF, FF}; pg8::StaticOrder S; S.init(M, D, G, bid);
        pg8::EpiOp<OpRes> E{{X2P, nullptr, ap->out, 0.5f}};
        pg8::gemm_phase(glds, g, S, E);
    }
    SEAM();
    PHASE(18) {
        PH_ARGS();
        for (int m = gw; m < M; m += NGW) norm_row(ap->out + (size_t)m * D, nullptr, INP(I_FN), nullptr, ap->out + (size_t)m * D, lane);
    }
}
constexpr int N_PHASES = 19;

extern "C" void kernel_launch(void* const* d_in, const int* in_sizes, int n_in, void* d_out, int out_size, void* d_ws, size_t ws_size, hipStream_t stream) {
    static int grid = 0;
    if (grid == 0) {
        if (n_in != 27 || in_sizes[0] != M * D || out_size != M * D || ws_size < WS_END) { fprintf(stderr, "kernel_launch: unexpected shapes (n_in %d, in0 %d, out %d, ws %zu)\n", n_in, n_in > 0 ? in_sizes[0] : -1, out_size, ws_size); grid = -1; return; }
        int dev = 0, cus = 0, per_cu = 0;
        hipGetDevice(&dev); hipDeviceGetAttribute(&cus, hipDeviceAttributeMultiprocessorCount, dev);
        if (hipFuncSetAttribute((const void*)mk_fwd, hipFuncAttributeMaxDynamicSharedMemorySize, LDS_BYTES) != hipSuccess) { fprintf(stderr, "kernel_launch: hipFuncSetAttribute failed\n"); grid = -1; return; }
        if (hipOccupancyMaxActiveBlocksPerMultiprocessor(&per_cu, (const void*)mk_fwd, NT, LDS_BYTES) != hipSuccess || per_cu < 1) { fprintf(stderr, "kernel_launch: occupancy query says %d\n", per_cu); per_cu = 1; }
        (void)hipGetLastError();
        grid = cus;
    }
    if (grid < 0) return;
    Args a{};
    for (int i = 0; i < 27; ++i) a.in[i] = (const float*)d_in[i];
    a.out = (float*)d_out; a.ws = (unsigned char*)d_ws;
#if MK_MULTI
    for (int p = 0; p < N_PHASES; ++p) { a.ph_lo = p; a.ph_hi = p + 1; hipLaunchKernelGGL(mk_fwd, dim3(grid), dim3(NT), LDS_BYTES, stream, a); }
#else
    a.ph_lo = 0; a.ph_hi = N_PHASES;
    void* kargs[] = {&a};
    hipError_t e = hipLaunchCooperativeKernel((const void*)mk_fwd, dim3(grid), dim3(NT), kargs, LDS_BYTES, stream);
    if (e != hipSuccess) fprintf(stderr, "kernel_launch: cooperative launch failed: %s (grid %d)\n", hipGetErrorString(e), grid);
#endif
}
```

Before: 5.994 ms.

## Fold RMSNorms into GEMM epilogues via atomic row sums and merge phases

The separate RMSNorm passes (phases 3, 15 and the recompute in phase 10) are removed. The residual GEMM epilogue now writes gain-scaled bf16 activations and atomically accumulates per-row sums of squares. The consuming GEMM epilogues apply the rsqrt row scale after the matmul. The attention/RWKV-prep and LSE-merge/LoRA phases are regrouped, which drops two grid barriers, and the thread-id and barrier setup is recomputed per phase to reduce register pressure. The costs are float atomics, unnormalised bf16 inputs to the GEMMs (a different rounding), and buffer aliasing such as the attention output moving into the output buffer.

```diff
diff --git a/kernel.hip b/kernel.hip
--- a/kernel.hip
+++ b/kernel.hip
@@ -14,6 +14,8 @@
 #define PROBE_MASK 0u
 #endif
 
+__device__ __forceinline__ int lane_id_fresh() { int l; asm volatile("v_mbcnt_lo_u32_b32 %0, -1, 0\n\tv_mbcnt_hi_u32_b32 %0, -1, %0" : "=v"(l)); return l; }
+#define KTID(wv) ((wv) * 64 + lane_id_fresh())
 namespace pg8 {
 #define PG8_LAS __attribute__((address_space(3)))
 typedef unsigned short bf16_t;
@@ -51,13 +53,14 @@
             for (int m = 0; m < 4; ++m) {
                 const int row = u.pm * BM + ai * HALF + wr * 64 + m * 16 + fr;
                 op(acc[ai][0][m][0], acc[ai][0][m][1], acc[ai][1][m][0], acc[ai][1][m][1], row, u.pn, wc, fq);
+                asm volatile("" ::: "memory");
             }
     }
 };
 
 template <class Epi, class Sched>
-__device__ __forceinline__ void gemm_phase(PG8_LAS unsigned char* lds, const Gemm g, const Sched& S, const Epi& E) {
-    int tid_ = threadIdx.x; asm volatile("" : "+v"(tid_));
+__device__ __forceinline__ void gemm_phase(PG8_LAS unsigned char* lds, const Gemm g, const Sched& S, const Epi& E, const int wv) {
+    int tid_ = KTID(wv);
     const int tid = tid_, wid = __builtin_amdgcn_readfirstlane(tid >> 6), lane = tid & 63, wr = wid >> 2, wc = wid & 3, fr = lane & 15, fq = lane >> 4;
     const int K = g.K, nt = K / BK;
     unsigned voffA[2], voffB[2];
@@ -117,7 +120,7 @@
             PG8_WAIT_V(8); PG8_WAIT_L(0); PG8_BAR; PG8_MMA(1, 0, At, B0); PG8_MMA(1, 1, At, B1); PG8_BAR; PG8_SCHED;
         }
         if (wr == 0) PG8_BAR;
-        E(acc, cur, wr, wc, fr, fq);
+        { const int le_ = lane_id_fresh(); E(acc, cur, wr, wc, le_ & 15, le_ >> 4); }
         if (!has_next) break;
 #pragma unroll
         for (int a = 0; a < 2; ++a)
@@ -175,6 +178,7 @@
 constexpr size_t WS_BC = 111 * MiB;
 constexpr size_t WS_LSE = 115 * MiB;
 constexpr size_t WS_BRKR = 118 * MiB;
+constexpr size_t WS_SS1 = 118 * MiB, WS_SS2 = WS_SS1 + MiB;
 constexpr size_t CH = 128 * MiB;
 constexpr size_t WS_C0 = 128 * MiB;
 #define WS_C(i) (WS_C0 + (size_t)(i) * CH)
@@ -194,10 +198,12 @@
     return v;
 }
 
+__device__ __forceinline__ float row_rs(const float* ss, int row) { return rsqrtf(ss[row] * (1.f / D) + NORM_EPS); }
 struct OpGateUp {
-    bf16_t* H;
-    __device__ __forceinline__ void operator()(const f32x4 g0, const f32x4 g1, const f32x4 u0, const f32x4 u1, int row, int pn, int wc, int fq) const {
+    bf16_t* H; const float* ss;
+    __device__ __forceinline__ void operator()(const f32x4 g0_, const f32x4 g1_, const f32x4 u0_, const f32x4 u1_, int row, int pn, int wc, int fq) const {
         const int col = pn * 128 + wc * 32 + 8 * fq; float o[8];
+        const float sc = ss ? row_rs(ss, row) : 1.f; const f32x4 g0 = g0_ * sc, g1 = g1_ * sc, u0 = u0_ * sc, u1 = u1_ * sc;
 #pragma unroll
         for (int i = 0; i < 4; ++i) { o[i] = g0[i] * sigm(g0[i]) * u0[i]; o[4 + i] = g1[i] * sigm(g1[i]) * u1[i]; }
         *(u32x4*)(H + (size_t)row * FF + col) = pack8(o);
@@ -216,20 +222,29 @@
     }
 };
 struct OpRes {
-    const float* base; const bf16_t* dlt; float* out; float scale;
-    __device__ __forceinline__ void half(const f32x4 a0, const f32x4 a1, size_t off) const {
-        f32x4 r0 = a0 * scale, r1 = a1 * scale;
+    const float* base; const bf16_t* dlt; float* out; float scale; bf16_t* dout; bf16_t* xg; const float* gain; float* ss;
+    __device__ __forceinline__ float half(const f32x4 a0, const f32x4 a1, size_t off, int col) const {
+        const float sc_ = scale; f32x4 r0, r1;
+#pragma unroll
+        for (int i = 0; i < 4; ++i) { r0[i] = a0[i] * sc_; r1[i] = a1[i] * sc_; }
+        if (dout) { u32x4 w; w.x = pk2(r0[0], r0[1]); w.y = pk2(r0[2], r0[3]); w.z = pk2(r1[0], r1[1]); w.w = pk2(r1[2], r1[3]); *(u32x4*)(dout + off) = w; }
         if (base) { r0 += *(const f32x4*)(base + off); r1 += *(const f32x4*)(base + off + 4); }
         if (dlt) { float d[8]; unpack8(*(const u32x4*)(dlt + off), d); r0 += (f32x4){d[0], d[1], d[2], d[3]}; r1 += (f32x4){d[4], d[5], d[6], d[7]}; }
-        *(f32x4*)(out + off) = r0; *(f32x4*)(out + off + 4) = r1;
+        if (out) { *(f32x4*)(out + off) = r0; *(f32x4*)(out + off + 4) = r1; }
+        float q = 0.f;
+        if (xg) { const f32x4 g0 = *(const f32x4*)(gain + col), g1 = *(const f32x4*)(gain + col + 4); const f32x4 y0 = r0 * g0, y1 = r1 * g1;
+            u32x4 w; w.x = pk2(y0[0], y0[1]); w.y = pk2(y0[2], y0[3]); w.z = pk2(y1[0], y1[1]); w.w = pk2(y1[2], y1[3]); *(u32x4*)(xg + off) = w;
+            q = (r0[0] * r0[0] + r0[1] * r0[1]) + (r0[2] * r0[2] + r0[3] * r0[3]) + (r1[0] * r1[0] + r1[1] * r1[1]) + (r1[2] * r1[2] + r1[3] * r1[3]); }
+        return q;
     }
     __device__ __forceinline__ void operator()(const f32x4 a0, const f32x4 a1, const f32x4 b0, const f32x4 b1, int row, int pn, int wc, int fq) const {
-        const size_t off = (size_t)row * D + pn * 256 + wc * 32 + 8 * fq;
-        half(a0, a1, off); half(b0, b1, off + 128);
+        const int col = pn * 256 + wc * 32 + 8 * fq; const size_t off = (size_t)row * D + col;
+        float q = half(a0, a1, off, col) + half(b0, b1, off + 128, col + 128);
+        if (xg) { q += __shfl_xor(q, 16); q += __shfl_xor(q, 32); if (fq == 0) atomicAdd(ss + row, q); }
     }
 };
 struct OpAttnQKV {
-    bf16_t* q; bf16_t* k; bf16_t* v; const float* rope;
+    bf16_t* q; bf16_t* k; bf16_t* v; const float* rope; const float* ss;
     __device__ __forceinline__ void half(const f32x4 a0, const f32x4 a1, bf16_t* dst, int row, int wc, int fq, int which) const {
         float o[8];
 #pragma unroll
@@ -255,15 +270,16 @@
     __device__ __forceinline__ void operator()(const f32x4 a0, const f32x4 a1, const f32x4 b0, const f32x4 b1, int row, int pn, int wc, int fq) const {
         const int which = pn / 3, col = (pn - which * 3) * 256 + wc * 32 + 8 * fq;
         bf16_t* base = q + (size_t)which * (CH / 2) + (size_t)row * AW + col;
-        half(a0, a1, base, row, wc, fq, which); half(b0, b1, base + 128, row, wc, fq, which);
+        const float sc = row_rs(ss, row);
+        half(a0 * sc, a1 * sc, base, row, wc, fq, which); half(b0 * sc, b1 * sc, base + 128, row, wc, fq, which);
     }
 };
 struct OpRwkvZ {
-    bf16_t* r; bf16_t* k; bf16_t* v; bf16_t* la; bf16_t* halo; bf16_t* halola;
+    bf16_t* r; bf16_t* k; bf16_t* v; bf16_t* la; const float* ss; bf16_t* halola;
     __device__ __forceinline__ void operator()(const f32x4 a0, const f32x4 a1, const f32x4 b0, const f32x4 b1, int row, int pn, int wc, int fq) const {
-        float o0[8], o1[8];
-#pragma unroll
-        for (int i = 0; i < 4; ++i) { o0[i] = a0[i]; o0[4 + i] = a1[i]; o1[i] = b0[i]; o1[4 + i] = b1[i]; }
+        float o0[8], o1[8]; const float sc = row_rs(ss, row);
+#pragma unroll
+        for (int i = 0; i < 4; ++i) { o0[i] = a0[i] * sc; o0[4 + i] = a1[i] * sc; o1[i] = b0[i] * sc; o1[4 + i] = b1[i] * sc; }
         const u32x4 w0 = pack8(o0), w1 = pack8(o1);
         const bool hrow = (row & 31) == 31;
         if (pn < 12) {
@@ -278,17 +294,17 @@
     }
 };
 struct OpGates {
-    bf16_t* ga; bf16_t* gr; const float* bias;
+    bf16_t* ga; bf16_t* gr; const float* bias; const float* ss;
     __device__ __forceinline__ void operator()(const f32x4 a0, const f32x4 a1, const f32x4 b0, const f32x4 b1, int row, int pn, int wc, int fq) const {
         const int s = pn >> 2, col = (pn & 3) * 256 + wc * 32 + 8 * fq; const float* bp = bias + s * 1024 + col;
-        bf16_t* dst = ga + (size_t)s * (CH / 2) + (size_t)row * D + col; float o[8];
+        bf16_t* dst = ga + (size_t)s * (CH / 2) + (size_t)row * D + col; float o[8]; const float sc = row_rs(ss, row);
         { const f32x4 c0 = *(const f32x4*)bp, c1 = *(const f32x4*)(bp + 4);
 #pragma unroll
-          for (int i = 0; i < 4; ++i) { o[i] = sigm(a0[i] + c0[i]); o[4 + i] = sigm(a1[i] + c1[i]); }
+          for (int i = 0; i < 4; ++i) { o[i] = sigm(a0[i] * sc + c0[i]); o[4 + i] = sigm(a1[i] * sc + c1[i]); }
           *(u32x4*)dst = pack8(o); }
         { const f32x4 c0 = *(const f32x4*)(bp + 128), c1 = *(const f32x4*)(bp + 132);
 #pragma unroll
-          for (int i = 0; i < 4; ++i) { o[i] = sigm(b0[i] + c0[i]); o[4 + i] = sigm(b1[i] + c1[i]); }
+          for (int i = 0; i < 4; ++i) { o[i] = sigm(b0[i] * sc + c0[i]); o[4 + i] = sigm(b1[i] * sc + c1[i]); }
           *(u32x4*)(dst + 128) = pack8(o); }
     }
 };
@@ -376,10 +392,10 @@
     AttnUnit a; const int rb = u & 63, bh = u >> 6; a.h = bh % 12; a.b = bh / 12; a.g = a.h >> 2; a.hg = a.h & 3;
     const int dsh = 2 * a.g, nb = 64 >> dsh; a.d = 1 << dsh; a.r = rb / nb; a.i = rb % nb; return a;
 }
-__device__ __forceinline__ void attn_phase(unsigned char* lds, const bf16_t* Q, const bf16_t* K, const bf16_t* V, bf16_t* Og, float* lse, int G, int bid) {
+__device__ __forceinline__ void attn_phase(unsigned char* lds, const bf16_t* Q, const bf16_t* K, const bf16_t* V, bf16_t* Og, float* lse, int G, int bid, const int wv) {
     bf16_t* Ks = (bf16_t*)lds;
     bf16_t* Vt = (bf16_t*)(lds + 36864);
-    int tid_ = threadIdx.x; asm volatile("" : "+v"(tid_));
+    int tid_ = KTID(wv);
     const int tid = tid_, w = tid >> 6, lane = tid & 63, fr = lane & 15, fq = lane >> 4;
     constexpr int NU = ATT_REP * BATCH * 12 * 64;
     u32x4 kreg[4], vreg[4];
@@ -469,8 +485,8 @@
 constexpr int SC_V = TC * 32 * 4;
 typedef float f32x2 __attribute__((ext_vector_type(2)));
 struct ScanOps { f32x4 a0, a1, q0, q1, w0, w1, b0, b1, k0, k1; f32x2 bk; float v; };
-__device__ __forceinline__ void scan_phase(unsigned char* lds, const bf16_t* Rz, const bf16_t* Wm, const bf16_t* Kz, const bf16_t* Vz, const bf16_t* Aa, const float* mu, const float* pkk, const float* pka, const float* prk, float* BCo, bf16_t* Y, int G, int bid) {
-    int tid_ = threadIdx.x; asm volatile("" : "+v"(tid_));
+__device__ __forceinline__ void scan_phase(unsigned char* lds, const bf16_t* Rz, const bf16_t* Wm, const bf16_t* Kz, const bf16_t* Vz, const bf16_t* Aa, const float* mu, const float* pkk, const float* pka, const float* prk, float* BCo, bf16_t* Y, int G, int bid, const int wv) {
+    int tid_ = KTID(wv);
     const int tid = tid_, w = __builtin_amdgcn_readfirstlane(tid >> 6), lane = tid & 63, kq = lane & 15, rw = lane >> 4;
     float* const kb0 = (float*)lds; float* const vb0 = (float*)(lds + 2 * SC_BUF); float* const yb0 = (float*)(lds + 2 * SC_BUF + 2 * SC_V);
     float* const bb0 = (float*)(lds + 2 * SC_BUF + 4 * SC_V);
@@ -615,10 +631,10 @@
     nloc = mine > 0u ? mine : 1u; nx = cnt > 0u ? cnt : 1u;
 }
 
-__device__ __forceinline__ void xcd_barrier(const XcdBarrier& b) {
+__device__ __forceinline__ void xcd_barrier(const XcdBarrier& b, const int wv) {
     asm volatile("s_waitcnt vmcnt(0)" ::: "memory");
     __syncthreads();
-    if (threadIdx.x == 0) {
+    if (KTID(wv) == 0) {
         unsigned* bar = b.bar;
         __builtin_amdgcn_s_waitcnt(0);
         unsigned nloc = b.st[0], nx = b.st[1];
@@ -647,18 +663,20 @@
 
 __global__ void __launch_bounds__(NT, 2) mk_fwd(Args args) {
     extern __shared__ __attribute__((aligned(16))) unsigned char lds[];
+    const int wv = __builtin_amdgcn_readfirstlane((int)threadIdx.x >> 6);
     const int G = gridDim.x, bid = blockIdx.x, NGW = G * NWAVES;
     PG8_LAS unsigned char* glds = (PG8_LAS unsigned char*)lds;
     typedef const __attribute__((address_space(4))) Args* ArgP;
 #define PH_ARGS() ArgP ap = (ArgP)__builtin_amdgcn_kernarg_segment_ptr(); asm volatile("" : "+s"(ap)); unsigned char* const ws = ap->ws; (void)ws; \
-    int tid = threadIdx.x; asm volatile("" : "+v"(tid)); const int lane = tid & 63, wave = __builtin_amdgcn_readfirstlane(tid >> 6), gw = bid * NWAVES + wave; (void)lane; (void)gw
+    const int tid = KTID(wv), lane = tid & 63, wave = wv, gw = bid * NWAVES + wave; (void)lane; (void)gw
 #define INP(i) (ap->in[i])
 #define WB(off) ((bf16_t*)(ws + (off)))
 #define CB(i) ((bf16_t*)(ws + WS_C(i)))
 #define D1P ((bf16_t*)ap->out)
 #define YSP ((bf16_t*)((unsigned char*)ap->out + CH))
 #define X2P ((float*)(ws + WS_C(2)))
-#define ATTOP (CB(0) + (size_t)3 * M * 256)
+#define ATTOP CB(2)
+#define OGP YSP
 #if MK_MULTI
     const int lo = args.ph_lo, hi = args.ph_hi; int ph = 0;
 #define SEAM() do { ++ph; } while (0)
@@ -668,12 +686,12 @@
     cg::grid_group grid = cg::this_grid();
     unsigned* const barw = (unsigned*)args.ws;
     volatile LAS unsigned* const bst = (volatile LAS unsigned*)((LAS unsigned char*)lds + LDS_BYTES - 64);
-    if (threadIdx.x < 2) bst[threadIdx.x] = 0u;
-    if (bid == 0) for (int i = threadIdx.x; i < XCD_BAR_WORDS; i += NT) barw[i] = 0u;
+    { const int t0 = KTID(wv); if (t0 < 2) bst[t0] = 0u; if (bid == 0) for (int i = t0; i < XCD_BAR_WORDS; i += NT) barw[i] = 0u; }
     __syncthreads();
-    XcdBarrier xbar; xbar.bar = barw; xbar.x = 0; xbar.st = bst;
-#define SEAM0() do { __threadfence(); grid.sync(); xbar = xcd_barrier_post(barw, bst); } while (0)
-#define SEAM() do { xcd_barrier(xbar); } while (0)
+#define XB_MAKE(xb_) XcdBarrier xb_; { ArgP ap_ = (ArgP)__builtin_amdgcn_kernarg_segment_ptr(); asm volatile("" : "+s"(ap_)); xb_.bar = (unsigned*)ap_->ws; xb_.x = xb_xcc_id(); \
+        xb_.st = (volatile LAS unsigned*)((LAS unsigned char*)lds + LDS_BYTES - 64); }
+#define SEAM0() do { __threadfence(); grid.sync(); XB_MAKE(xb0_); if (KTID(wv) == 0) (void)xb_add(&xb0_.bar[XB_XCNT(xb0_.x)], 1u); } while (0)
+#define SEAM() do { XB_MAKE(xb1_); xcd_barrier(xb1_, wv); } while (0)
 #define IN() true
 #endif
 #define PHASE(p) for (int rep_ = 0; IN() && rep_ < 1 + (int)((PROBE_MASK >> (p)) & 1u); ++rep_)
@@ -702,41 +720,35 @@
             ((float*)(ws + WS_ROPE))[pos * 16 + j] = __builtin_amdgcn_cosf(rf); ((float*)(ws + WS_ROPE))[pos * 16 + 8 + j] = __builtin_amdgcn_sinf(rf);
         }
         for (int m = gw; m < M; m += NGW) norm_row(INP(I_X) + (size_t)m * D, nullptr, INP(I_F1N), CB(0) + (size_t)m * D, nullptr, lane);
+        for (int i = bid * NT + tid; i < M; i += G * NT) { ((float*)(ws + WS_SS1))[i] = 0.f; ((float*)(ws + WS_SS2))[i] = 0.f; }
     }
     SEAM0();
     PHASE(1) {
         PH_ARGS();
         pg8::Gemm g{CB(0), WB(WS_WGU1), M, 2 * FF, D, D, D}; pg8::StaticOrder S; S.init(M, 2 * FF, G, bid);
-        pg8::EpiOp<OpGateUp> E{{CB(1)}};
-        pg8::gemm_phase(glds, g, S, E);
+        pg8::EpiOp<OpGateUp> E{{CB(1), nullptr}};
+        pg8::gemm_phase(glds, g, S, E, wv);
     }
     SEAM();
     PHASE(2) {
         PH_ARGS();
         pg8::Gemm g{CB(1), WB(WS_WD1), M, D, FF, FF, FF}; pg8::StaticOrder S; S.init(M, D, G, bid);
-        pg8::EpiOp<OpStoreBf16> E{{D1P, D, 0.5f}};
-        pg8::gemm_phase(glds, g, S, E);
-    }
-    SEAM();
-    PHASE(3) {
-        PH_ARGS();
-        for (int m = gw; m < M; m += NGW) norm_row(INP(I_X) + (size_t)m * D, D1P + (size_t)m * D, INP(I_MN), CB(0) + (size_t)m * D, nullptr, lane);
+        pg8::EpiOp<OpRes> E{{INP(I_X), nullptr, nullptr, 0.5f, D1P, CB(0), INP(I_MN), ((float*)(ws + WS_SS1))}};
+        pg8::gemm_phase(glds, g, S, E, wv);
     }
     SEAM();
     PHASE(4) {
         PH_ARGS();
         { pg8::Gemm g{CB(0), WB(WS_WIN), M, 2304, D, D, D}; pg8::StaticOrder S; S.init(M, 2304, G, bid);
-          pg8::EpiOp<OpAttnQKV> E{{CB(1), CB(2), CB(3), ((float*)(ws + WS_ROPE))}};
-          pg8::gemm_phase(glds, g, S, E); }
+          pg8::EpiOp<OpAttnQKV> E{{CB(1), CB(2), CB(3), ((float*)(ws + WS_ROPE)), ((float*)(ws + WS_SS1))}};
+          pg8::gemm_phase(glds, g, S, E, wv); }
         { pg8::Gemm g{CB(0), WB(WS_WIN) + (size_t)2304 * D, M, 3584, D, D, D}; pg8::StaticOrder S; S.init(M, 3584, G, bid);
-          pg8::EpiOp<OpRwkvZ> E{{CB(4), CB(5), CB(6), WB(WS_LA), WB(WS_HALO), WB(WS_HALOLA)}};
-          pg8::gemm_phase(glds, g, S, E); }
-    }
-    SEAM();
-    PHASE(5) { PH_ARGS(); attn_phase(lds, CB(1), CB(2), CB(3), CB(0), (float*)(ws + WS_LSE), G, bid); }
-    SEAM();
-    PHASE(6) {
-        PH_ARGS();
+          pg8::EpiOp<OpRwkvZ> E{{CB(4), CB(5), CB(6), WB(WS_LA), ((float*)(ws + WS_SS1)), WB(WS_HALOLA)}};
+          pg8::gemm_phase(glds, g, S, E, wv); }
+    }
+    SEAM();
+    PHASE(5) {
+        PH_ARGS(); attn_phase(lds, CB(1), CB(2), CB(3), OGP, (float*)(ws + WS_LSE), G, bid, wv);
         const float* mu = INP(I_MU) + 3072;
         for (int grp = gw; grp < M / 32; grp += NGW) {
             if (lane < 48) {
@@ -767,38 +779,37 @@
                 }
             }
         }
+    }
+    SEAM();
+    PHASE(7) {
+        PH_ARGS();
         for (int it = gw; it < M / 2; it += NGW) {
             const int row = it * 2 + (lane >> 5), pc = lane & 31, hg = pc >> 3;
             const float l0 = ((float*)(ws + WS_LSE))[((size_t)0 * M + row) * 4 + hg], l1 = ((float*)(ws + WS_LSE))[((size_t)1 * M + row) * 4 + hg], l2 = ((float*)(ws + WS_LSE))[((size_t)2 * M + row) * 4 + hg];
             const float mx = fmaxf(l0, fmaxf(l1, l2)); float w0 = __expf(l0 - mx), w1 = __expf(l1 - mx), w2 = __expf(l2 - mx);
             const float iw = 1.f / (w0 + w1 + w2); w0 *= iw; w1 *= iw; w2 *= iw;
             float a[8], bb[8], c[8], o[8];
-            unpack8(*(const u32x4*)(CB(0) + ((size_t)0 * M + row) * 256 + pc * 8), a); unpack8(*(const u32x4*)(CB(0) + ((size_t)1 * M + row) * 256 + pc * 8), bb);
-            unpack8(*(const u32x4*)(CB(0) + ((size_t)2 * M + row) * 256 + pc * 8), c);
+            unpack8(*(const u32x4*)(OGP + ((size_t)0 * M + row) * 256 + pc * 8), a); unpack8(*(const u32x4*)(OGP + ((size_t)1 * M + row) * 256 + pc * 8), bb);
+            unpack8(*(const u32x4*)(OGP + ((size_t)2 * M + row) * 256 + pc * 8), c);
 #pragma unroll
             for (int i = 0; i < 8; ++i) o[i] = w0 * a[i] + w1 * bb[i] + w2 * c[i];
             *(u32x4*)(ATTOP + (size_t)row * 256 + pc * 8) = pack8(o);
         }
-    }
-    SEAM();
-    PHASE(7) {
-        PH_ARGS();
         { pg8::Gemm g{WB(WS_LA), WB(WS_LW), M, D, 128, LAW, 128}; pg8::StaticOrder S; S.init(M, D, G, bid);
           pg8::EpiOp<OpLora<0>> E{{CB(1), INP(I_W0)}};
-          pg8::gemm_phase(glds, g, S, E); }
+          pg8::gemm_phase(glds, g, S, E, wv); }
         { pg8::Gemm g{WB(WS_LA) + 64, WB(WS_LA2), M, D, 128, LAW, 128}; pg8::StaticOrder S; S.init(M, D, G, bid);
           pg8::EpiOp<OpLora<1>> E{{CB(3), INP(I_A0)}};
-          pg8::gemm_phase(glds, g, S, E); }
-    }
-    SEAM();
-    PHASE(9) { PH_ARGS(); scan_phase(lds, CB(4), CB(1), CB(5), CB(6), CB(3), INP(I_MU), INP(I_KK), INP(I_KA), INP(I_RK), (float*)(ws + WS_BC), YSP, G, bid); }
+          pg8::gemm_phase(glds, g, S, E, wv); }
+    }
+    SEAM();
+    PHASE(9) { PH_ARGS(); scan_phase(lds, CB(4), CB(1), CB(5), CB(6), CB(3), INP(I_MU), INP(I_KK), INP(I_KA), INP(I_RK), (float*)(ws + WS_BC), YSP, G, bid, wv); }
     SEAM();
     PHASE(10) {
         PH_ARGS();
         { pg8::Gemm g{WB(WS_LA) + 128, WB(WS_LG), M, D, 256, LAW, 256}; pg8::StaticOrder S; S.init(M, D, G, bid);
           pg8::EpiOp<OpStoreBf16> E{{CB(1), D, 1.0f}};
-          pg8::gemm_phase(glds, g, S, E); }
-        for (int m = gw; m < M; m += NGW) norm_row(INP(I_X) + (size_t)m * D, D1P + (size_t)m * D, INP(I_MN), CB(2) + (size_t)m * D, nullptr, lane);
+          pg8::gemm_phase(glds, g, S, E, wv); }
     }
     SEAM();
     PHASE(11) {
@@ -829,45 +840,40 @@
     SEAM();
     PHASE(12) {
         PH_ARGS();
-        { pg8::Gemm g{CB(2), WB(WS_WIN) + (size_t)5888 * D, M, 2048, D, D, D}; pg8::StaticOrder S; S.init(M, 2048, G, bid);
-          pg8::EpiOp<OpGates> E{{CB(4), CB(5), INP(I_GB)}};
-          pg8::gemm_phase(glds, g, S, E); }
+        { pg8::Gemm g{CB(0), WB(WS_WIN) + (size_t)5888 * D, M, 2048, D, D, D}; pg8::StaticOrder S; S.init(M, 2048, G, bid);
+          pg8::EpiOp<OpGates> E{{CB(4), CB(5), INP(I_GB), ((float*)(ws + WS_SS1))}};
+          pg8::gemm_phase(glds, g, S, E, wv); }
         { pg8::Gemm g{ATTOP, WB(WS_WUP), M, D, 256, 256, 256}; pg8::StaticOrder S; S.init(M, D, G, bid);
           pg8::EpiOp<OpStoreBf16> E{{CB(6), D, 1.0f}};
-          pg8::gemm_phase(glds, g, S, E); }
+          pg8::gemm_phase(glds, g, S, E, wv); }
     }
     SEAM();
     PHASE(13) {
         PH_ARGS();
         pg8::Gemm g{CB(3), WB(WS_WOUT), M, D, D, D, D}; pg8::StaticOrder S; S.init(M, D, G, bid);
         pg8::EpiOp<OpMerge> E{{CB(4), CB(6), CB(5), CB(1)}};
-        pg8::gemm_phase(glds, g, S, E);
+        pg8::gemm_phase(glds, g, S, E, wv);
     }
     SEAM();
     PHASE(14) {
         PH_ARGS();
         pg8::Gemm g{CB(1), WB(WS_WO), M, D, D, D, D}; pg8::StaticOrder S; S.init(M, D, G, bid);
-        pg8::EpiOp<OpRes> E{{INP(I_X), D1P, X2P, 1.0f}};
-        pg8::gemm_phase(glds, g, S, E);
-    }
-    SEAM();
-    PHASE(15) {
-        PH_ARGS();
-        for (int m = gw; m < M; m += NGW) norm_row(X2P + (size_t)m * D, nullptr, INP(I_F2N), CB(0) + (size_t)m * D, nullptr, lane);
+        pg8::EpiOp<OpRes> E{{INP(I_X), D1P, X2P, 1.0f, nullptr, CB(0), INP(I_F2N), ((float*)(ws + WS_SS2))}};
+        pg8::gemm_phase(glds, g, S, E, wv);
     }
     SEAM();
     PHASE(16) {
         PH_ARGS();
         pg8::Gemm g{CB(0), WB(WS_WGU2), M, 2 * FF, D, D, D}; pg8::StaticOrder S; S.init(M, 2 * FF, G, bid);
-        pg8::EpiOp<OpGateUp> E{{CB(4)}};
-        pg8::gemm_phase(glds, g, S, E);
+        pg8::EpiOp<OpGateUp> E{{CB(4), ((float*)(ws + WS_SS2))}};
+        pg8::gemm_phase(glds, g, S, E, wv);
     }
     SEAM();
     PHASE(17) {
         PH_ARGS();
         pg8::Gemm g{CB(4), WB(WS_WD2), M, D, FF, FF, FF}; pg8::StaticOrder S; S.init(M, D, G, bid);
-        pg8::EpiOp<OpRes> E{{X2P, nullptr, ap->out, 0.5f}};
-        pg8::gemm_phase(glds, g, S, E);
+        pg8::EpiOp<OpRes> E{{X2P, nullptr, ap->out, 0.5f, nullptr, nullptr, nullptr, nullptr}};
+        pg8::gemm_phase(glds, g, S, E, wv);
     }
     SEAM();
     PHASE(18) {
```

Result: faster. 5.863 ms (-2.2%).
